# Kernel tuning notes

Measured on AMD Instinct MI355X. Metric: run time of the kernel, lower is better.

The kernel has to match this reference:

```python
"""Two-layer bidirectional hybrid encoder trunk.

Layer 0 (even): macaron half-step SwiGLU -> parallel head groups of
  [A] FNet Fourier mixing (real part of 2-D DFT over (positions, group channels))
  [B] chunked gMLP spatial gating (u * (W_s v + b) within 128-position chunks)
  sharing one combined input projection and one output projection -> macaron half-step SwiGLU.
Layer 1 (odd): macaron half-step SwiGLU -> [C] grouped-query attention with per-head
  RMS-normalised q/k and 2-D axial rotary positions (row = t // GRID_W, col = t % GRID_W),
  bidirectional, swept in 128-query blocks -> macaron half-step SwiGLU.
Final RMSNorm.

Input  x: (BATCH, SEQ, D_MODEL) float32
Output  : (BATCH, SEQ, D_MODEL)
"""
import jax, jax.numpy as jnp
from jax import lax

D_MODEL = 1024
BATCH = 1
SEQ = 16384
DEPTH = 2

GRID_W = 64
N_FOURIER_GROUPS = 4
FOURIER_GROUP_DIM = D_MODEL // 8
FOURIER_WIDTH = N_FOURIER_GROUPS * FOURIER_GROUP_DIM
CHUNK = 128
N_GATE_GROUPS = 4
GATE_GROUP_DIM = D_MODEL // 8
GATE_WIDTH = N_GATE_GROUPS * GATE_GROUP_DIM
AB_IN_WIDTH = FOURIER_WIDTH + 2 * GATE_WIDTH
AB_OUT_WIDTH = FOURIER_WIDTH + GATE_WIDTH
HEAD_DIM = 128
N_HEADS = D_MODEL // HEAD_DIM
N_KV_HEADS = 2
KV_GROUP = N_HEADS // N_KV_HEADS
QKV_WIDTH = (N_HEADS + 2 * N_KV_HEADS) * HEAD_DIM
Q_BLOCK = 128
ROPE_THETA = 10000.0
ROPE_FREQS_PER_AXIS = HEAD_DIM // 4
D_FF = ((8 * D_MODEL // 3 + 255) // 256) * 256
EPS = 1e-6
N_EVEN = (DEPTH + 1) // 2
N_ODD = DEPTH // 2


def rmsnorm(x, g):
    xf = x.astype(jnp.float32)
    y = xf * lax.rsqrt(jnp.mean(xf * xf, axis=-1, keepdims=True) + EPS)
    return (y * g.astype(jnp.float32)).astype(x.dtype)


def swiglu(h, w_gate, w_up, w_down):
    return (jax.nn.silu(h @ w_gate) * (h @ w_up)) @ w_down


def fourier_gating_mixer(h, w_in, v_norm, w_s, b_s, w_out):
    """Parallel head groups: FNet Fourier groups + chunked gMLP spatial-gating groups."""
    B, S, _ = h.shape
    z = h @ w_in
    f = z[..., :FOURIER_WIDTH].reshape(B, S, N_FOURIER_GROUPS, FOURIER_GROUP_DIM)
    f = jnp.fft.fft2(f.astype(jnp.float32), axes=(1, 3), norm="ortho").real
    f = f.astype(h.dtype).reshape(B, S, FOURIER_WIDTH)
    uv = jax.nn.gelu(z[..., FOURIER_WIDTH:])
    u = uv[..., :GATE_WIDTH]
    v = rmsnorm(uv[..., GATE_WIDTH:].reshape(B, S, N_GATE_GROUPS, GATE_GROUP_DIM), v_norm)
    vc = v.reshape(B, S // CHUNK, CHUNK, N_GATE_GROUPS, GATE_GROUP_DIM)
    s = jnp.einsum('gpq,bcqgd->bcpgd', w_s, vc) + b_s.T[None, None, :, :, None]
    gated = u * s.reshape(B, S, GATE_WIDTH)
    return jnp.concatenate([f, gated], axis=-1) @ w_out


def axial_rope_tables(S):
    rows = S // GRID_W
    row_idx = jnp.broadcast_to(jnp.arange(rows)[:, None], (rows, GRID_W)).reshape(S)
    col_idx = jnp.broadcast_to(jnp.arange(GRID_W)[None, :], (rows, GRID_W)).reshape(S)
    inv_freq = ROPE_THETA ** (-jnp.arange(ROPE_FREQS_PER_AXIS, dtype=jnp.float32) / ROPE_FREQS_PER_AXIS)
    ang = jnp.concatenate([row_idx.astype(jnp.float32)[:, None] * inv_freq[None, :],
                           col_idx.astype(jnp.float32)[:, None] * inv_freq[None, :]], axis=-1)
    return jnp.cos(ang), jnp.sin(ang)


def apply_rope(x, cos, sin):
    B, S, H, D = x.shape
    xp = x.astype(jnp.float32).reshape(B, S, H, D // 2, 2)
    x0, x1 = xp[..., 0], xp[..., 1]
    c = cos[None, :, None, :]
    s = sin[None, :, None, :]
    y = jnp.stack([x0 * c - x1 * s, x0 * s + x1 * c], axis=-1)
    return y.reshape(B, S, H, D).astype(x.dtype)


def axial_gqa(h, w_qkv, q_norm, k_norm, w_o):
    B, S, _ = h.shape
    qkv = h @ w_qkv
    q = qkv[..., :N_HEADS * HEAD_DIM].reshape(B, S, N_HEADS, HEAD_DIM)
    k = qkv[..., N_HEADS * HEAD_DIM:(N_HEADS + N_KV_HEADS) * HEAD_DIM].reshape(B, S, N_KV_HEADS, HEAD_DIM)
    v = qkv[..., (N_HEADS + N_KV_HEADS) * HEAD_DIM:].reshape(B, S, N_KV_HEADS, HEAD_DIM)
    cos, sin = axial_rope_tables(S)
    q = apply_rope(rmsnorm(q, q_norm), cos, sin) * (HEAD_DIM ** -0.5)
    k = apply_rope(rmsnorm(k, k_norm), cos, sin)
    nb = S // Q_BLOCK
    qb = q.reshape(B, nb, Q_BLOCK, N_KV_HEADS, KV_GROUP, HEAD_DIM).transpose(1, 0, 2, 3, 4, 5)

    def block(q_blk):
        sc = jnp.einsum('bqkgd,bskd->bkgqs', q_blk, k, preferred_element_type=jnp.float32)
        p = jax.nn.softmax(sc, axis=-1)
        return jnp.einsum('bkgqs,bskd->bqkgd', p.astype(v.dtype), v)

    o = lax.map(block, qb)
    o = o.transpose(1, 0, 2, 3, 4, 5).reshape(B, S, N_HEADS * HEAD_DIM)
    return o @ w_o


def setup_inputs(seed: int = 0) -> dict:
    key = jax.random.key(seed)
    ks = jax.random.split(key, 24)
    f32 = jnp.float32

    def w(k, shape, fan_in):
        return jax.random.normal(k, shape, f32) * (fan_in ** -0.5)

    def gain(k, shape):
        return 1.0 + 0.02 * jax.random.normal(k, shape, f32)

    return {
        "x": jax.random.normal(ks[0], (BATCH, SEQ, D_MODEL), f32),
        "ffn1_norm": gain(ks[1], (DEPTH, D_MODEL)),
        "ffn1_w_gate": w(ks[2], (DEPTH, D_MODEL, D_FF), D_MODEL),
        "ffn1_w_up": w(ks[3], (DEPTH, D_MODEL, D_FF), D_MODEL),
        "ffn1_w_down": w(ks[4], (DEPTH, D_FF, D_MODEL), D_FF),
        "mix_norm": gain(ks[5], (DEPTH, D_MODEL)),
        "ab_w_in": w(ks[6], (N_EVEN, D_MODEL, AB_IN_WIDTH), D_MODEL),
        "ab_v_norm": gain(ks[7], (N_EVEN, N_GATE_GROUPS, GATE_GROUP_DIM)),
        "ab_w_s": w(ks[8], (N_EVEN, N_GATE_GROUPS, CHUNK, CHUNK), CHUNK),
        "ab_b_s": gain(ks[9], (N_EVEN, N_GATE_GROUPS, CHUNK)),
        "ab_w_out": w(ks[10], (N_EVEN, AB_OUT_WIDTH, D_MODEL), AB_OUT_WIDTH),
        "attn_w_qkv": w(ks[11], (N_ODD, D_MODEL, QKV_WIDTH), D_MODEL),
        "attn_q_norm": gain(ks[12], (N_ODD, HEAD_DIM)),
        "attn_k_norm": gain(ks[13], (N_ODD, HEAD_DIM)),
        "attn_w_o": w(ks[14], (N_ODD, N_HEADS * HEAD_DIM, D_MODEL), N_HEADS * HEAD_DIM),
        "ffn2_norm": gain(ks[15], (DEPTH, D_MODEL)),
        "ffn2_w_gate": w(ks[16], (DEPTH, D_MODEL, D_FF), D_MODEL),
        "ffn2_w_up": w(ks[17], (DEPTH, D_MODEL, D_FF), D_MODEL),
        "ffn2_w_down": w(ks[18], (DEPTH, D_FF, D_MODEL), D_FF),
        "final_norm": gain(ks[19], (D_MODEL,)),
    }


def reference(x, ffn1_norm, ffn1_w_gate, ffn1_w_up, ffn1_w_down, mix_norm,
              ab_w_in, ab_v_norm, ab_w_s, ab_b_s, ab_w_out,
              attn_w_qkv, attn_q_norm, attn_k_norm, attn_w_o,
              ffn2_norm, ffn2_w_gate, ffn2_w_up, ffn2_w_down, final_norm):
    for layer in range(DEPTH):
        x = x + 0.5 * swiglu(rmsnorm(x, ffn1_norm[layer]), ffn1_w_gate[layer],
                             ffn1_w_up[layer], ffn1_w_down[layer])
        h = rmsnorm(x, mix_norm[layer])
        i = layer // 2
        if layer % 2 == 0:
            x = x + fourier_gating_mixer(h, ab_w_in[i], ab_v_norm[i], ab_w_s[i],
                                         ab_b_s[i], ab_w_out[i])
        else:
            x = x + axial_gqa(h, attn_w_qkv[i], attn_q_norm[i], attn_k_norm[i], attn_w_o[i])
        x = x + 0.5 * swiglu(rmsnorm(x, ffn2_norm[layer]), ffn2_w_gate[layer],
                             ffn2_w_up[layer], ffn2_w_down[layer])
    return rmsnorm(x, final_norm)
```

## Files before the change

kernel.hip:

```cpp
#include <hip/hip_runtime.h>
#include <hip/hip_bf16.h>
#include <cstdio>
#include <cstdint>
#include <cmath>
#define MK_MODE 0
#define MK_OPT_MASK 0x7f
namespace pg8 {
#define PG8_LAS __attribute__((address_space(3)))
typedef unsigned short bf16_t;
typedef short bf16x8 __attribute__((ext_vector_type(8)));
typedef float f32x4 __attribute__((ext_vector_type(4)));
typedef unsigned u32x4 __attribute__((ext_vector_type(4)));
typedef unsigned u32x2 __attribute__((ext_vector_type(2)));
constexpr int BM = 256, BK = 64, HALF = 128, HTB = HALF * BK * 2  , STAGE_BYTES = 8 * HTB, NXCD = 8, WGM = 8;

__host__ __device__ __forceinline__ int lds_byte(int r, int c) { const int st = (r >> 4) * 2 + (c >> 5), rr = r & 15, cc = c & 31, ob = rr * 64 + cc * 2; return st * 1024 + (ob ^ (((ob >> 9) & 1) << 5)); }
__host__ __device__ __forceinline__ void stage_rc(int b, int& R, int& C) { const int st = b / 1024, sb = b % 1024, swz = sb ^ (((sb >> 9) & 1) << 5); R = (st >> 1) * 16 + swz / 64; C = (st & 1) * 32 + (swz % 64) / 2; }
__host__ __device__ __forceinline__ int perm32(int rho) { const int n = rho >> 4, i = rho & 15; return 8 * (i >> 2) + 4 * n + (i & 3); }

struct Unit { int pm, pn; };
struct Gemm { const bf16_t* A; const bf16_t* Bt; int M, N, K; };

struct StaticOrder {
    int nM, nN, nwg, G, c;
    __host__ __device__ void init(int M, int N, int G_, int c_) { nM = M / BM; nN = N / BM; nwg = nM * nN; G = G_; c = c_; }
    __host__ __device__ bool next(int i, Unit& u) const {
        const long L = (long)i * G + c; if (L >= nwg) return false;
        int wgid = (int)L; { const int q = nwg / NXCD, r = nwg % NXCD, xcd = wgid % NXCD, off = wgid / NXCD; wgid = (xcd < r ? xcd * (q + 1) : r * (q + 1) + (xcd - r) * q) + off; }
        const int nig = WGM * nN, gid = wgid / nig, fm = gid * WGM, gsz = (nM - fm) < WGM ? (nM - fm) : WGM;
        u.pm = fm + ((wgid % nig) % gsz); u.pn = (wgid % nig) / gsz; return true;
    }
    __device__ __forceinline__ void a_ready(const Unit&) const {}
    __device__ __forceinline__ void done(const Unit&) const {}
};

__device__ __forceinline__ unsigned cvt_pk_bf16(float lo, float hi) { unsigned r; asm volatile("v_cvt_pk_bf16_f32 %0, %1, %2" : "=v"(r) : "v"(lo), "v"(hi)); return r; }
constexpr float RMS_EPS = 1e-6f;
__device__ __forceinline__ float silu_f(float x) { return x * __builtin_amdgcn_rcpf(1.0f + __builtin_amdgcn_exp2f(-1.4426950408889634f * x)); }
__device__ __forceinline__ float gelu_f(float x) { const float t = x * (1.0f + 0.044715f * x * x); return x * __builtin_amdgcn_rcpf(1.0f + __builtin_amdgcn_exp2f(-2.302208198f * t)); }

struct EpiGU {
    static constexpr bool PERM = true, AFTER_DRAIN = false;
    bf16_t* act; int ldc; const float* rowss; float inv_d;
    __device__ __forceinline__ void operator()(const f32x4 (&acc)[2][2][4][2], const Unit& u, int wr, int wc, int fr, int fq) const {
        const int row0 = u.pm * BM + wr * 64 + fr, col0 = u.pn * HALF + wc * 32 + 8 * fq;
#pragma unroll
        for (int ai = 0; ai < 2; ++ai)
#pragma unroll
            for (int m = 0; m < 4; ++m) { const int row = row0 + ai * HALF + m * 16; const float r = __builtin_amdgcn_rsqf(rowss[row] * inv_d + RMS_EPS);
                float o[8];
#pragma unroll
                for (int n = 0; n < 2; ++n)
#pragma unroll
                    for (int e = 0; e < 4; ++e) o[4 * n + e] = silu_f(acc[ai][0][m][n][e] * r) * (acc[ai][1][m][n][e] * r);
                u32x4 w; w.x = cvt_pk_bf16(o[0], o[1]); w.y = cvt_pk_bf16(o[2], o[3]); w.z = cvt_pk_bf16(o[4], o[5]); w.w = cvt_pk_bf16(o[6], o[7]);
                *(u32x4*)(act + (size_t)row * ldc + col0) = w; asm volatile("" ::: "memory"); }
    }
};
struct EpiRes {
    static constexpr bool PERM = false, AFTER_DRAIN = false;
    const float* xin; float* xout; bf16_t* xb; float* ss_out; float alpha;
    __device__ __forceinline__ void operator()(const f32x4 (&acc)[2][2][4][2], const Unit& u, int wr, int wc, int fr, int fq) const {
        const int row0 = u.pm * BM + wr * 64 + fr, col0 = u.pn * BM + wc * 32 + 4 * fq;
#pragma unroll
        for (int ai = 0; ai < 2; ++ai)
#pragma unroll
            for (int m = 0; m < 4; ++m) { const int row = row0 + ai * HALF + m * 16; const size_t off = (size_t)row * 1024 + col0; float ss = 0.f;
                f32x4 old[2][2];
#pragma unroll
                for (int bj = 0; bj < 2; ++bj)
#pragma unroll
                    for (int n = 0; n < 2; ++n) old[bj][n] = *(const f32x4*)(xin + off + bj * HALF + n * 16);
#pragma unroll
                for (int bj = 0; bj < 2; ++bj)
#pragma unroll
                    for (int n = 0; n < 2; ++n) { const f32x4 v = old[bj][n] + acc[ai][bj][m][n] * alpha; *(f32x4*)(xout + off + bj * HALF + n * 16) = v;
                        u32x2 w; w.x = cvt_pk_bf16(v[0], v[1]); w.y = cvt_pk_bf16(v[2], v[3]); *(u32x2*)(xb + off + bj * HALF + n * 16) = w;
                        ss += (v[0] * v[0] + v[1] * v[1]) + (v[2] * v[2] + v[3] * v[3]); }
                ss += __shfl_xor(ss, 16); ss += __shfl_xor(ss, 32);
                if (fq == 0) atomicAdd(ss_out + row, ss);
                asm volatile("" ::: "memory"); }
    }
};
struct EpiRoute {
    static constexpr bool PERM = true, AFTER_DRAIN = false;
    bf16_t* d0; bf16_t* d1; size_t d12; int ld1; int act_from; const float* rowss; float inv_d;
    __device__ __forceinline__ void operator()(const f32x4 (&acc)[2][2][4][2], const Unit& u, int wr, int wc, int fr, int fq) const {
        const int row0 = u.pm * BM + wr * 64 + fr; const int pn = u.pn;
        bf16_t* base = pn < 4 ? d0 + pn * BM : d1 + (size_t)(pn - 4) * d12; const int ld = pn < 4 ? 1024 : ld1; const bool act = pn >= act_from;
        const int col0 = wc * 32 + 8 * fq;
#pragma unroll
        for (int ai = 0; ai < 2; ++ai)
#pragma unroll
            for (int m = 0; m < 4; ++m) { const int row = row0 + ai * HALF + m * 16; const float r = __builtin_amdgcn_rsqf(rowss[row] * inv_d + RMS_EPS);
                bf16_t* rowp = base + (size_t)row * ld + col0;
#pragma unroll
                for (int bj = 0; bj < 2; ++bj) { float o[8];
#pragma unroll
                    for (int n = 0; n < 2; ++n)
#pragma unroll
                        for (int e = 0; e < 4; ++e) o[4 * n + e] = acc[ai][bj][m][n][e] * r;
                    if (act) {
#pragma unroll
                        for (int e = 0; e < 8; ++e) o[e] = gelu_f(o[e]); }
                    u32x4 w; w.x = cvt_pk_bf16(o[0], o[1]); w.y = cvt_pk_bf16(o[2], o[3]); w.z = cvt_pk_bf16(o[4], o[5]); w.w = cvt_pk_bf16(o[6], o[7]);
                    *(u32x4*)(rowp + bj * HALF) = w; } asm volatile("" ::: "memory"); }
    }
};
template <class Epi, class Sched, bool ALIGN_EPI = false, bool SP2 = false>
__device__ __forceinline__ void gemm_phase(PG8_LAS unsigned char* lds, const Gemm g, const Sched& S, const Epi& E) {
    int tid_ = threadIdx.x; asm volatile("" : "+v"(tid_));
    const int tid = tid_, wid = __builtin_amdgcn_readfirstlane(tid >> 6), lane = tid & 63, wr = wid >> 2, wc = wid & 3, fr = lane & 15, fq = lane >> 4;
    const int K = g.K, nt = K / BK;
    unsigned voffA[2], voffB[2];
#pragma unroll
    for (int i = 0; i < 2; ++i) { int R, C; stage_rc(tid * 16 + i * 8192, R, C); const int Rb = Epi::PERM ? ((R & ~31) + perm32(R & 31)) : R;
        voffA[i] = (unsigned)(R * K + C) * 2u; voffB[i] = (unsigned)(Rb * K + C) * 2u; }
    const size_t kstep = (size_t)(BK * 2);
    const size_t hstep = (size_t)HALF * K * 2;
    const size_t tstep = 2 * hstep;
    const unsigned ldsw = (unsigned)wid * 1024u;
    const int aoff = lds_byte(wr * 64 + fr, fq * 8), boff = lds_byte(wc * 32 + fr, fq * 8);
#define PG8_SA(b, h) (((b) * 2 + (h)) * HTB)
#define PG8_SB(b, h) ((4 + (b) * 2 + (h)) * HTB)
#define PG8_STAGE(bufoff, gbase, voff) do { _Pragma("unroll") for (int _i = 0; _i < 2; ++_i) \
        __builtin_amdgcn_global_load_lds((const unsigned*)((const char*)(gbase) + (voff)[_i]), (PG8_LAS unsigned*)(lds + (bufoff) + ldsw + _i * 8192), 16, 0, 0); } while (0)
#define PG8_LDA(dst, b, h) do { _Pragma("unroll") for (int m = 0; m < 4; ++m) _Pragma("unroll") for (int k = 0; k < 2; ++k) dst[m][k] = *(const PG8_LAS bf16x8*)(lds + PG8_SA(b, h) + aoff + m * 2048 + k * 1024); } while (0)
#define PG8_LDB(dst, b, h) do { _Pragma("unroll") for (int n = 0; n < 2; ++n) _Pragma("unroll") for (int k = 0; k < 2; ++k) dst[n][k] = *(const PG8_LAS bf16x8*)(lds + PG8_SB(b, h) + boff + n * 2048 + k * 1024); } while (0)
#define PG8_MMA(ai, bj, At, Bt) do { __builtin_amdgcn_s_setprio(1); _Pragma("unroll") for (int m = 0; m < 4; ++m) _Pragma("unroll") for (int n = 0; n < 2; ++n) _Pragma("unroll") for (int k = 0; k < 2; ++k) \
        acc[ai][bj][m][n] = __builtin_amdgcn_mfma_f32_16x16x32_bf16(Bt[n][k], At[m][k], acc[ai][bj][m][n], 0, 0, 0); __builtin_amdgcn_s_setprio(0); } while (0)
#define PG8_WAIT_V(n) asm volatile("s_waitcnt vmcnt(" #n ")" ::: "memory")
#define PG8_WAIT_L(n) asm volatile("s_waitcnt lgkmcnt(" #n ")" ::: "memory")
#define PG8_BAR __builtin_amdgcn_s_barrier()
#define PG8_SCHED __builtin_amdgcn_sched_barrier(0)
    Unit cur, nxt; int ui = 0;
    if (!S.next(0, cur)) return;
    f32x4 acc[2][2][4][2];
#pragma unroll
    for (int a = 0; a < 2; ++a)
#pragma unroll
        for (int b = 0; b < 2; ++b)
#pragma unroll
            for (int m = 0; m < 4; ++m)
#pragma unroll
                for (int n = 0; n < 2; ++n) acc[a][b][m][n] = (f32x4){0.f, 0.f, 0.f, 0.f};
    bf16x8 At[4][2], B0[2][2], B1[2][2];
    const char* cA = (const char*)g.A + (size_t)cur.pm * tstep; const char* cB = (const char*)g.Bt + (size_t)cur.pn * tstep;
    S.a_ready(cur);
    if constexpr (SP2) {
        PG8_STAGE(PG8_SB(0, 0), cB, voffB); PG8_STAGE(PG8_SB(0, 1), cB + hstep, voffB); PG8_STAGE(PG8_SA(0, 0), cA, voffA); PG8_STAGE(PG8_SA(0, 1), cA + hstep, voffA);
        if (wr == 1) PG8_BAR;
        PG8_WAIT_V(2); PG8_BAR;
        PG8_STAGE(PG8_SB(1, 0), cB + kstep, voffB); PG8_STAGE(PG8_SA(1, 0), cA + kstep, voffA); PG8_STAGE(PG8_SB(1, 1), cB + hstep + kstep, voffB);
        PG8_WAIT_V(6); PG8_BAR;
    } else {
        PG8_STAGE(PG8_SB(0, 0), cB, voffB); PG8_STAGE(PG8_SA(0, 0), cA, voffA); PG8_STAGE(PG8_SB(0, 1), cB + hstep, voffB); PG8_STAGE(PG8_SA(0, 1), cA + hstep, voffA);
        if (wr == 1) PG8_BAR;
        PG8_WAIT_V(4); PG8_BAR;
        PG8_STAGE(PG8_SB(1, 0), cB + kstep, voffB); PG8_STAGE(PG8_SA(1, 0), cA + kstep, voffA); PG8_STAGE(PG8_SB(1, 1), cB + hstep + kstep, voffB);
        PG8_WAIT_V(6); PG8_BAR;
    }
    for (;;) {
        const bool has_next = S.next(ui + 1, nxt);
        const char* nA = has_next ? (const char*)g.A + (size_t)nxt.pm * tstep : cA; const char* nB = has_next ? (const char*)g.Bt + (size_t)nxt.pn * tstep : cB;
        for (int t = 0; t < nt; t += 2) {
            const bool last = (t == nt - 2);
            const char* a1 = cA + (size_t)(t + 1) * kstep;
            const char* a2 = last ? nA : cA + (size_t)(t + 2) * kstep; const char* b2 = last ? nB : cB + (size_t)(t + 2) * kstep;
            const char* a3 = a2 + kstep; const char* b3 = b2 + kstep;
            if (last && has_next) S.a_ready(nxt);
            if constexpr (SP2) {
            PG8_LDB(B0, 0, 0); PG8_LDB(B1, 0, 1); PG8_SCHED; PG8_LDA(At, 0, 0); PG8_STAGE(PG8_SA(1, 1), a1 + hstep, voffA);
            PG8_WAIT_V(8); PG8_WAIT_L(0); PG8_BAR; PG8_MMA(0, 0, At, B0); PG8_MMA(0, 1, At, B1); PG8_BAR; PG8_SCHED;
            PG8_LDA(At, 0, 1); PG8_STAGE(PG8_SB(0, 0), b2, voffB); PG8_STAGE(PG8_SB(0, 1), b2 + hstep, voffB); PG8_STAGE(PG8_SA(0, 0), a2, voffA);
            PG8_WAIT_V(8); PG8_WAIT_L(0); PG8_BAR; PG8_MMA(1, 0, At, B0); PG8_MMA(1, 1, At, B1); PG8_BAR; PG8_SCHED;
            PG8_LDB(B0, 1, 0); PG8_LDB(B1, 1, 1); PG8_SCHED; PG8_LDA(At, 1, 0); PG8_STAGE(PG8_SA(0, 1), a2 + hstep, voffA);
            PG8_WAIT_V(8); PG8_WAIT_L(0); PG8_BAR; PG8_MMA(0, 0, At, B0); PG8_MMA(0, 1, At, B1); PG8_BAR; PG8_SCHED;
            PG8_LDA(At, 1, 1); PG8_STAGE(PG8_SB(1, 0), b3, voffB); PG8_STAGE(PG8_SB(1, 1), b3 + hstep, voffB); PG8_STAGE(PG8_SA(1, 0), a3, voffA);
            PG8_WAIT_V(8); PG8_WAIT_L(0); PG8_BAR; PG8_MMA(1, 0, At, B0); PG8_MMA(1, 1, At, B1); PG8_BAR; PG8_SCHED;
            } else {
            PG8_LDB(B0, 0, 0); PG8_SCHED; PG8_LDA(At, 0, 0); PG8_STAGE(PG8_SA(1, 1), a1 + hstep, voffA);
            PG8_WAIT_L(8); PG8_BAR; PG8_WAIT_L(0); PG8_MMA(0, 0, At, B0); PG8_BAR; PG8_SCHED;
            PG8_LDB(B1, 0, 1); PG8_STAGE(PG8_SB(0, 0), b2, voffB);
            PG8_BAR; PG8_WAIT_L(0); PG8_MMA(0, 1, At, B1); PG8_BAR;
            PG8_LDA(At, 0, 1); PG8_STAGE(PG8_SA(0, 0), a2, voffA);
            PG8_BAR; PG8_WAIT_L(0); PG8_MMA(1, 0, At, B0); PG8_BAR; PG8_SCHED;
            PG8_STAGE(PG8_SB(0, 1), b2 + hstep, voffB);
            PG8_WAIT_V(6); PG8_BAR; PG8_MMA(1, 1, At, B1); PG8_BAR;
            PG8_LDB(B0, 1, 0); PG8_SCHED; PG8_LDA(At, 1, 0); PG8_STAGE(PG8_SA(0, 1), a2 + hstep, voffA);
            PG8_WAIT_L(8); PG8_BAR; PG8_WAIT_L(0); PG8_MMA(0, 0, At, B0); PG8_BAR; PG8_SCHED;
            PG8_LDB(B1, 1, 1); PG8_STAGE(PG8_SB(1, 0), b3, voffB);
            PG8_BAR; PG8_WAIT_L(0); PG8_MMA(0, 1, At, B1); PG8_BAR;
            PG8_LDA(At, 1, 1); PG8_STAGE(PG8_SA(1, 0), a3, voffA);
            PG8_BAR; PG8_WAIT_L(0); PG8_MMA(1, 0, At, B0); PG8_BAR; PG8_SCHED;
            PG8_STAGE(PG8_SB(1, 1), b3 + hstep, voffB);
            PG8_WAIT_V(6); PG8_BAR; PG8_MMA(1, 1, At, B1); PG8_BAR;
            }
        }
        if constexpr (ALIGN_EPI) { if (wr == 0) PG8_BAR; }
        if constexpr (!Epi::AFTER_DRAIN) { E(acc, cur, wr, wc, fr, fq); S.done(cur); }
        if (!has_next) break;
#pragma unroll
        for (int a = 0; a < 2; ++a)
#pragma unroll
            for (int b = 0; b < 2; ++b)
#pragma unroll
                for (int m = 0; m < 4; ++m)
#pragma unroll
                    for (int n = 0; n < 2; ++n) acc[a][b][m][n] = (f32x4){0.f, 0.f, 0.f, 0.f};
        cur = nxt; cA = nA; cB = nB; ++ui;
        if constexpr (ALIGN_EPI) { if (wr == 1) PG8_BAR; }
    }
    PG8_WAIT_V(0);
    if constexpr (!ALIGN_EPI) { if (wr == 0) PG8_BAR; }
    PG8_BAR;
    if constexpr (Epi::AFTER_DRAIN) { E.fused(acc, cur, wr, wc, fr, fq, lds, wid, lane); S.done(cur); }
#undef PG8_SA
#undef PG8_SB
#undef PG8_STAGE
#undef PG8_LDA
#undef PG8_LDB
#undef PG8_MMA
#undef PG8_WAIT_V
#undef PG8_WAIT_L
#undef PG8_BAR
#undef PG8_SCHED
}
}
namespace att {
using bf16 = __hip_bfloat16;
constexpr int   D = 128, NW = 8, QBLK = 32, KVBLK = 64;
constexpr float SCALE = 0.088388347648318440f;
constexpr float THR = 8.f;
constexpr int SDEPTH = 2;
constexpr int LDQ = 1024, LDK = 256, LDO = 1024;
constexpr size_t SHM_V = KVBLK * D * 2, SHM_K = KVBLK * D * 2, SHM_ATTN = 2 * SHM_V + 2 * SHM_K + NW * 64 * 4;

using bf16x8 = __attribute__((ext_vector_type(8))) short;
using s16x4  = __attribute__((ext_vector_type(4))) short;
using f32x16 = __attribute__((ext_vector_type(16))) float;
using u32x4  = __attribute__((ext_vector_type(4))) unsigned;
#define KSWZ(row, colB) ((row) * 256 + ((colB) ^ (((row) & 7) << 4)))
#define SBAR() __builtin_amdgcn_sched_barrier(0)
__device__ __forceinline__ int crow(int r, int hi) { return (r & 3) + 8 * (r >> 2) + 4 * hi; }
__device__ __forceinline__ unsigned cvtpk(float lo, float hi) { unsigned r; asm volatile("v_cvt_pk_bf16_f32 %0, %1, %2" : "=v"(r) : "v"(lo), "v"(hi)); return r; }
__device__ __forceinline__ unsigned short f2bf(float f) { return (unsigned short)(cvtpk(f, 0.f) & 0xffffu); }
__device__ __forceinline__ float bf2f(unsigned short h) { return __uint_as_float((unsigned)h << 16); }

__device__ __forceinline__ void partialSM(f32x16& p0, f32x16& p1, float& m_reg, float& mn, float& alpha) {
  constexpr float C = SCALE * 1.4426950408889634f;
  float pmax = p0[0]; for (int r = 1; r < 16; ++r) pmax = fmaxf(pmax, p0[r]); for (int r = 0; r < 16; ++r) pmax = fmaxf(pmax, p1[r]);
  { auto rr = __builtin_amdgcn_permlane32_swap(__float_as_uint(pmax), __float_as_uint(pmax), false, false);
    pmax = fmaxf(__uint_as_float(rr[0]), __uint_as_float(rr[1])); }
  if (__builtin_expect(__all(pmax - m_reg <= THR / SCALE), 1)) { mn = m_reg; alpha = 1.f; }
  else { mn = fmaxf(m_reg, pmax); alpha = __builtin_amdgcn_exp2f((m_reg - mn) * C); m_reg = mn; }
  float mnC = -mn * C;
  for (int r = 0; r < 16; ++r) p0[r] = fmaf(p0[r], C, mnC); for (int r = 0; r < 16; ++r) p1[r] = fmaf(p1[r], C, mnC);
  for (int r = 0; r < 16; ++r) p0[r] = __builtin_amdgcn_exp2f(p0[r]);
}
__device__ __forceinline__ void finishSM(f32x16& p0, f32x16& p1, float alpha, float& l_reg, bf16x8& pa0, bf16x8& pa1, bf16x8& pa2, bf16x8& pa3) {
  for (int r = 0; r < 16; ++r) p1[r] = __builtin_amdgcn_exp2f(p1[r]);
  float ps = 0; for (int r = 0; r < 16; ++r) ps += p0[r]; for (int r = 0; r < 16; ++r) ps += p1[r];
  { auto rr = __builtin_amdgcn_permlane32_swap(__float_as_uint(ps), __float_as_uint(ps), false, false);
    ps = __uint_as_float(rr[0]) + __uint_as_float(rr[1]); }
  l_reg = l_reg * alpha + ps;
#define PK4(P, BASE, OUT) do { unsigned a0 = cvtpk(P[BASE + 0], P[BASE + 1]), a1 = cvtpk(P[BASE + 2], P[BASE + 3]);   \
    unsigned b0 = cvtpk(P[BASE + 4], P[BASE + 5]), b1 = cvtpk(P[BASE + 6], P[BASE + 7]);                              \
    auto r0 = __builtin_amdgcn_permlane32_swap(a0, b0, false, false); auto r1 = __builtin_amdgcn_permlane32_swap(a1, b1, false, false); \
    u32x4 w = {r0[0], r1[0], r0[1], r1[1]}; OUT = *reinterpret_cast<bf16x8*>(&w); } while (0)
  PK4(p0, 0, pa0); PK4(p0, 8, pa1); PK4(p1, 0, pa2); PK4(p1, 8, pa3);
#undef PK4
}
__device__ __forceinline__ void qkt(f32x16& p0, f32x16& p1, const bf16* Ks, const bf16x8* qr, int r32, int hi) {
  p0 = f32x16{}; p1 = f32x16{};
  for (int d0 = 0; d0 < 8; ++d0) { int cb = (d0 * 16 + hi * 8) * 2;
    bf16x8 b0 = *reinterpret_cast<const bf16x8*>((const char*)Ks + KSWZ(r32, cb));
    bf16x8 b1 = *reinterpret_cast<const bf16x8*>((const char*)Ks + KSWZ(32 + r32, cb));
    p0 = __builtin_amdgcn_mfma_f32_32x32x16_bf16(b0, qr[d0], p0, 0, 0, 0);
    p1 = __builtin_amdgcn_mfma_f32_32x32x16_bf16(b1, qr[d0], p1, 0, 0, 0); }
}
__device__ __forceinline__ int v_st(int k, int c) { const int kk = (k & ~0xC) | ((k & 4) << 1) | ((k & 8) >> 1); return ((kk >> 3) * 4 + (c >> 5)) * 512 + ((kk & 7) * 32 + (c & 31)) * 2; }
__device__ __forceinline__ int v_rd_base(int lane) { return ((lane & 3) << 3) | (((lane >> 2) & 3) << 6) | (((lane >> 4) & 1) << 5) | (((lane >> 5) & 1) << 8); }
constexpr int v_rd_off(int d0, int ks, int half) { return d0 * 512 + ks * 4096 + half * 2048; }
template <int OFF> __device__ __forceinline__ s16x4 tr_read(int vb) {
  s16x4 r; asm volatile("ds_read_b64_tr_b16 %0, %1 offset:%2" : "=&v"(r) : "v"(vb), "i"(OFF) : "memory"); return r;
}
template <int D0> __device__ __forceinline__ void pv_one(f32x16& od, int vb, bf16x8 pa0, bf16x8 pa1, bf16x8 pa2, bf16x8 pa3) {
  const s16x4 l0 = tr_read<v_rd_off(D0, 0, 0)>(vb), h0 = tr_read<v_rd_off(D0, 0, 1)>(vb), l1 = tr_read<v_rd_off(D0, 1, 0)>(vb), h1 = tr_read<v_rd_off(D0, 1, 1)>(vb);
  const s16x4 l2 = tr_read<v_rd_off(D0, 2, 0)>(vb), h2 = tr_read<v_rd_off(D0, 2, 1)>(vb), l3 = tr_read<v_rd_off(D0, 3, 0)>(vb), h3 = tr_read<v_rd_off(D0, 3, 1)>(vb);
  asm volatile("s_waitcnt lgkmcnt(0)" ::: "memory"); SBAR();
#define PK(L, H) (bf16x8){L[0], L[1], L[2], L[3], H[0], H[1], H[2], H[3]}
  od = __builtin_amdgcn_mfma_f32_32x32x16_bf16(pa0, PK(l0, h0), od, 0, 0, 0);
  od = __builtin_amdgcn_mfma_f32_32x32x16_bf16(pa1, PK(l1, h1), od, 0, 0, 0);
  od = __builtin_amdgcn_mfma_f32_32x32x16_bf16(pa2, PK(l2, h2), od, 0, 0, 0);
  od = __builtin_amdgcn_mfma_f32_32x32x16_bf16(pa3, PK(l3, h3), od, 0, 0, 0);
#undef PK
}
__device__ __forceinline__ void pv_d0(f32x16* o, int vb, bf16x8 pa0, bf16x8 pa1, bf16x8 pa2, bf16x8 pa3) {
  pv_one<0>(o[0], vb, pa0, pa1, pa2, pa3); pv_one<1>(o[1], vb, pa0, pa1, pa2, pa3); pv_one<2>(o[2], vb, pa0, pa1, pa2, pa3); pv_one<3>(o[3], vb, pa0, pa1, pa2, pa3);
}

__device__ __forceinline__ void attn_dense_body(const bf16* Qb, const bf16* __restrict__ Kh, const bf16* __restrict__ Vh, bf16* Ob, int seq, char* lds) {
  int tid_ = threadIdx.x; asm volatile("" : "+v"(tid_));
  const int tid = tid_, wid = tid >> 6, lane = tid & 63, r32 = lane & 31, hi = lane >> 5;
  bf16* V_lds = (bf16*)lds; bf16* K_lds = (bf16*)(lds + 2 * SHM_V);
  float* ws = (float*)(lds + 2 * SHM_V + 2 * SHM_K) + wid * 64; float* li_l = ws; float* al_l = ws + 32;
  float m_reg = -1e30f, l_reg = 0; f32x16 o[4] = {}; bf16x8 qr[8];
  const bf16* Qw = Qb + (long)(wid * QBLK + r32) * LDQ + hi * 8;
#pragma unroll
  for (int d0 = 0; d0 < 8; ++d0) qr[d0] = *reinterpret_cast<const bf16x8*>(Qw + d0 * 16);
  const int sr = tid >> 4, sc = (tid & 15) * 8, vst0 = v_st(sr, sc), vst1 = v_st(32 + sr, sc);
  const int vb0 = (int)(uintptr_t)V_lds + v_rd_base(lane);
  struct { bf16x8 vs0, vs1, ks0, ks1; } sr_[SDEPTH];
#define SLOAD(i, k0) do { sr_[i].vs0 = *reinterpret_cast<const bf16x8*>(&Vh[(long)((k0) + sr) * LDK + sc]); sr_[i].vs1 = *reinterpret_cast<const bf16x8*>(&Vh[(long)((k0) + 32 + sr) * LDK + sc]); \
    sr_[i].ks0 = *reinterpret_cast<const bf16x8*>(&Kh[(long)((k0) + sr) * LDK + sc]); sr_[i].ks1 = *reinterpret_cast<const bf16x8*>(&Kh[(long)((k0) + 32 + sr) * LDK + sc]); } while (0)
#define SWRITE(b, i) do { *(bf16x8*)((char*)V_lds + (b) * SHM_V + vst0) = sr_[i].vs0;          \
    *(bf16x8*)((char*)V_lds + (b) * SHM_V + vst1) = sr_[i].vs1; int kc = sc * 2;               \
    *(bf16x8*)((char*)K_lds + (b) * SHM_K + KSWZ(sr, kc)) = sr_[i].ks0;                       \
    *(bf16x8*)((char*)K_lds + (b) * SHM_K + KSWZ(32 + sr, kc)) = sr_[i].ks1; } while (0)
#define SWAIT() do { asm volatile("s_waitcnt vmcnt(4)" ::: "memory"); } while (0)
#define RESC(a) do { if (__any((a) < 1.f)) { if (hi == 0) al_l[r32] = (a); asm volatile("s_waitcnt lgkmcnt(0)" ::: "memory"); \
    for (int d = 0; d < 4; ++d) for (int r = 0; r < 16; ++r) o[d][r] *= al_l[crow(r, hi)]; } } while (0)
  f32x16 pA0, pA1, pB0, pB1; float mnA, mnB, alA, alB; bf16x8 pa0, pa1, pa2, pa3; const int NT = seq / KVBLK;
  constexpr int SE = 0, SO = SDEPTH - 1;
  SLOAD(SE, 0); asm volatile("s_waitcnt vmcnt(0)" ::: "memory"); SWRITE(0, SE); __syncthreads();
  qkt(pA0, pA1, K_lds, qr, r32, hi); partialSM(pA0, pA1, m_reg, mnA, alA);
  SLOAD(SO, KVBLK); if (2 < NT) SLOAD(SE, 2 * KVBLK);
  SWAIT(); SWRITE(1, SO); __syncthreads();
  for (int j = 1; j + 1 < NT; j += 2) {
    SBAR(); qkt(pB0, pB1, (bf16*)((char*)K_lds + SHM_K), qr, r32, hi);
    finishSM(pA0, pA1, alA, l_reg, pa0, pa1, pa2, pa3); SBAR();
    SLOAD(SO, (j + SDEPTH) * KVBLK); SBAR();
    pv_d0(o, vb0, pa0, pa1, pa2, pa3); partialSM(pB0, pB1, m_reg, mnB, alB);
    __syncthreads(); SWAIT(); SWRITE(0, SE);
    RESC(alB); __syncthreads();
    SBAR(); qkt(pA0, pA1, K_lds, qr, r32, hi);
    finishSM(pB0, pB1, alB, l_reg, pa0, pa1, pa2, pa3); SBAR();
    if (j + 3 < NT) SLOAD(SE, (j + 1 + SDEPTH) * KVBLK); SBAR();
    pv_d0(o, vb0 + (int)SHM_V, pa0, pa1, pa2, pa3); partialSM(pA0, pA1, m_reg, mnA, alA);
    __syncthreads(); SWAIT(); SWRITE(1, SO);
    RESC(alA); __syncthreads();
  }
  SBAR(); qkt(pB0, pB1, (bf16*)((char*)K_lds + SHM_K), qr, r32, hi);
  finishSM(pA0, pA1, alA, l_reg, pa0, pa1, pa2, pa3); SBAR();
  pv_d0(o, vb0, pa0, pa1, pa2, pa3); partialSM(pB0, pB1, m_reg, mnB, alB);
  __syncthreads(); RESC(alB);
  finishSM(pB0, pB1, alB, l_reg, pa0, pa1, pa2, pa3); SBAR();
  pv_d0(o, vb0 + (int)SHM_V, pa0, pa1, pa2, pa3);
  if (hi == 0) li_l[r32] = l_reg; asm volatile("s_waitcnt lgkmcnt(0)" ::: "memory");
  float rli[16];
#pragma unroll
  for (int r = 0; r < 16; ++r) rli[r] = __builtin_amdgcn_rcpf(li_l[crow(r, hi)]);
  unsigned short* Ow = (unsigned short*)Ob + (long)(wid * QBLK) * LDO;
#pragma unroll
  for (int r = 0; r < 16; ++r) { int orow = crow(r, hi);
    for (int d0 = 0; d0 < 4; ++d0) Ow[(long)orow * LDO + d0 * 32 + r32] = f2bf(o[d0][r] * rli[r]); }
  __syncthreads();
#undef SLOAD
#undef SWRITE
#undef SWAIT
#undef RESC
}
}
constexpr int NWAVES = 8;
constexpr int M = 16384, D = 1024, FF = 2816, NGU = 2 * FF, NIN = 1536, NQKV = 1536;
constexpr size_t MiB = 1u << 20;
constexpr size_t WS_CTL = 0, CTL_ZERO_BYTES = 1 * MiB;
constexpr size_t WS_ROWSS = 128 * 1024;
constexpr size_t WS_TAB = 1 * MiB;
constexpr size_t TAB_ROPE = WS_TAB;
constexpr size_t TAB_TW = WS_TAB + 96 * 1024;
constexpr size_t TAB_P1 = WS_TAB + 224 * 1024;
constexpr size_t TAB_P2 = WS_TAB + 288 * 1024;
constexpr size_t TAB_WS = WS_TAB + 416 * 1024;
constexpr size_t WS_WGU = 2 * MiB;
constexpr size_t WS_WD = WS_WGU + 44 * MiB;
constexpr size_t WS_WIN = WS_WD + 22 * MiB;
constexpr size_t WS_WOUT = WS_WIN + 3 * MiB;
constexpr size_t WS_WQKV = WS_WOUT + 2 * MiB;
constexpr size_t WS_WO = WS_WQKV + 3 * MiB;
constexpr size_t WS_XB = WS_WO + 2 * MiB;
constexpr size_t WS_ACT = WS_XB + 32 * MiB;
constexpr size_t WS_AB = WS_ACT, WS_GV = WS_ACT + 32 * MiB, WS_BT = WS_ACT + 48 * MiB;
constexpr size_t WS_QB = WS_ACT, WS_KB = WS_ACT + 32 * MiB, WS_VB = WS_ACT + 40 * MiB;
constexpr size_t WS_END = WS_ACT + 88 * MiB;
static_assert(WS_XB == 78 * MiB && WS_END <= 256 * MiB && WS_BT + 32 * MiB <= WS_END, "d_ws map");
constexpr int CW_TMO = 0, CW_BAR = 4096;
constexpr int RING_BYTES = 131072, LDSCTL_OFF = RING_BYTES, MISC_OFF = LDSCTL_OFF + 320, LDS_BYTES = 147456;

#define GAS __attribute__((address_space(1)))
#define LAS __attribute__((address_space(3)))
typedef unsigned short bf16;
typedef unsigned v4u __attribute__((ext_vector_type(4)));
typedef float f32x4 __attribute__((ext_vector_type(4)));
typedef short bf16x8 __attribute__((ext_vector_type(8)));
typedef float f32x16 __attribute__((ext_vector_type(16)));
typedef GAS unsigned gu32;
#define RLX_AGENT __ATOMIC_RELAXED, __HIP_MEMORY_SCOPE_AGENT
#define LDS_WAIT() asm volatile("s_waitcnt lgkmcnt(0)" ::: "memory")
#define VM_WAIT() asm volatile("s_waitcnt vmcnt(0)" ::: "memory")
__device__ __forceinline__ unsigned f2bf(float f) { unsigned u = __builtin_bit_cast(unsigned, f); return (u + 0x7fffu + ((u >> 16) & 1u)) >> 16; }
__device__ __forceinline__ unsigned pk2(float lo, float hi) { return f2bf(lo) | (f2bf(hi) << 16); }
__device__ __forceinline__ float bf2f(unsigned h) { return __uint_as_float(h << 16); }

#define XB_TMO      128
#define XB_XCNT(j)  (256  + 64 * (j))
#define XB_XSUB(j)  (1280 + 64 * (j))
#define XB_XGEN(j)  (2304 + 64 * (j))
#define XB_TOP      3328
#define XB_TOPGEN   3392
#define XCD_BAR_WORDS 3456
#define XB_SPIN_CAP (1u << 18)

__device__ __forceinline__ unsigned xb_ld(unsigned* p)              { return __hip_atomic_load(p, __ATOMIC_RELAXED, __HIP_MEMORY_SCOPE_AGENT); }
__device__ __forceinline__ unsigned xb_add(unsigned* p, unsigned v) { return __hip_atomic_fetch_add(p, v, __ATOMIC_RELAXED, __HIP_MEMORY_SCOPE_AGENT); }
__device__ __forceinline__ unsigned xb_xcc_id() { return (unsigned)__builtin_amdgcn_s_getreg((3 << 11) | 20) & 0xFu; }
#define XB_SPIN(cond, bar) do { unsigned _sp = 0; while (cond) { __builtin_amdgcn_s_sleep(1); \
    if ((++_sp & 255u) == 0u) { if (xb_ld(&(bar)[XB_TMO])) break; if (_sp > XB_SPIN_CAP) { atomicAdd(&(bar)[XB_TMO], 1u); break; } } } } while (0)

struct XcdBarrier {
    unsigned* bar; unsigned x;
    volatile LAS unsigned* st;
};

__device__ __forceinline__ XcdBarrier xcd_barrier_post(unsigned* bar, volatile LAS unsigned* st) {
    XcdBarrier b; b.bar = bar; b.x = xb_xcc_id(); b.st = st;
    if (threadIdx.x == 0) (void)xb_add(&bar[XB_XCNT(b.x)], 1u);
    return b;
}
__device__ __forceinline__ void xcd_barrier_complete(unsigned* bar, unsigned x, unsigned& nloc, unsigned& nx) {
    const unsigned G = gridDim.x * gridDim.y * gridDim.z;
    unsigned sum, cnt, mine, sp = 0u;
    for (;;) {
        sum = 0u; cnt = 0u; mine = 0u;
#pragma unroll
        for (unsigned j = 0; j < 16; ++j) { const unsigned c = xb_ld(&bar[XB_XCNT(j)]); sum += c; cnt += (c > 0u) ? 1u : 0u; mine = (j == x) ? c : mine; }
        if (sum == G) break;
        __builtin_amdgcn_s_sleep(1);
        if ((++sp & 255u) == 0u) { if (xb_ld(&bar[XB_TMO])) break; if (sp > XB_SPIN_CAP) { atomicAdd(&bar[XB_TMO], 1u); break; } }
    }
    nloc = mine > 0u ? mine : 1u; nx = cnt > 0u ? cnt : 1u;
}

__device__ __forceinline__ void xcd_barrier(const XcdBarrier& b) {
    asm volatile("s_waitcnt vmcnt(0)" ::: "memory");
    __syncthreads();
    if (threadIdx.x == 0) {
        unsigned* bar = b.bar;
        __builtin_amdgcn_s_waitcnt(0);
        unsigned nloc = b.st[0], nx = b.st[1];
        if (nloc == 0u) { xcd_barrier_complete(bar, b.x, nloc, nx); b.st[0] = nloc; b.st[1] = nx; }
        const unsigned old = xb_add(&bar[XB_XSUB(b.x)], 1u);
        const unsigned gen = old / nloc;
        if (old + 1u == (gen + 1u) * nloc) {
            __builtin_amdgcn_fence(__ATOMIC_RELEASE, "agent");
            asm volatile("s_waitcnt vmcnt(0)" ::: "memory");
            const unsigned og = xb_add(&bar[XB_TOP], 1u);
            const unsigned tg = og / nx;
            if (og + 1u == (tg + 1u) * nx) xb_add(&bar[XB_TOPGEN], 1u);
            else XB_SPIN(xb_ld(&bar[XB_TOPGEN]) == tg, bar);
            __builtin_amdgcn_fence(__ATOMIC_ACQUIRE, "agent");
            xb_add(&bar[XB_XGEN(b.x)], 1u);
            asm volatile("s_waitcnt vmcnt(0)" ::: "memory");
        } else {
            XB_SPIN(xb_ld(&bar[XB_XGEN(b.x)]) == gen, bar);
            __builtin_amdgcn_fence(__ATOMIC_ACQUIRE, "agent");
            asm volatile("s_waitcnt vmcnt(0)" ::: "memory");
        }
    }
    __syncthreads();
}


struct Args { const float* in[20]; float* out; unsigned char* ws; const float* xsrc; int ph_lo, ph_hi, li, ss_idx; };
struct Frame {
    LAS unsigned char* lds; int tid, lane, wave, vcu, G;
    float* out; unsigned char* ws;
};
#ifndef MK_PHASES
#define MK_PHASES 0x3ffff
#endif
__device__ __forceinline__ float wave_sum(float v) {
#pragma unroll
    for (int o = 1; o < 64; o <<= 1) v += __shfl_xor(v, o);
    return v;
}
template <class Src>
__device__ __forceinline__ void p0_titem(Src src, bf16* dst, int dld, LAS float* scr, int lane) {
#pragma unroll 8
    for (int i = 0; i < 32; ++i) { const int kk = 2 * i + (lane >> 5); scr[kk * 33 + (lane & 31)] = src(kk, lane & 31); }
    LDS_WAIT(); asm volatile("" ::: "memory");
    const int c = lane & 7;
#pragma unroll
    for (int j = 0; j < 4; ++j) { const int n = (lane >> 3) + 8 * j; const LAS float* s = scr + (8 * c) * 33 + n;
        v4u o; o.x = pk2(s[0 * 33], s[1 * 33]); o.y = pk2(s[2 * 33], s[3 * 33]); o.z = pk2(s[4 * 33], s[5 * 33]); o.w = pk2(s[6 * 33], s[7 * 33]);
        *(GAS v4u*)(dst + (size_t)n * dld + 8 * c) = o; }
    LDS_WAIT(); asm volatile("" ::: "memory");
}
__device__ __forceinline__ void p0_plain(const float* W, int ldw, int N, const float* gain, bf16* dst, int dld, int gu_half  , LAS float* scr, int item, int lane) {
    const int nblk = N / 32, kb = item / nblk, nb = item % nblk, k0 = 64 * kb, n0 = 32 * nb;
    const int drow0 = gu_half < 0 ? n0 : 256 * (n0 >> 7) + 128 * gu_half + (n0 & 127);
    const float* Wp = W + (size_t)k0 * ldw + n0; const float* gp = gain ? gain + k0 : nullptr;
    p0_titem([=](int kk, int nn) { const float w = Wp[(size_t)kk * ldw + nn]; return gp ? w * gp[kk] : w; }, dst + (size_t)drow0 * dld + k0, dld, scr, lane);
}
__device__ __forceinline__ void p0_prologue(Frame& F, const Args& A) {
    LAS float* scr = (LAS float*)(F.lds + F.wave * 16384);
    const int gw = F.vcu * NWAVES + F.wave, NGW = F.G * NWAVES, lane = F.lane;
    unsigned char* ws = F.ws;
    LAS float* ctab = scr + 64 * 33 + 16;
    { float s, c; sincospif((float)lane / 64.f, &s, &c); ctab[lane] = c; sincospif((float)(lane + 64) / 64.f, &s, &c); ctab[lane + 64] = c; }
    LDS_WAIT();
    constexpr int I_G = 16 * 88, I_D = 44 * 32, I_F = 3 * I_G;
    constexpr int I_INUV = 16 * 32, I_OUTG = 8 * 32, I_OUTF = 8 * 32, I_QKV = 16 * 48, I_O = 16 * 32, I_FOLD = 128 * 4 * 2;
    constexpr int NITEMS = 4 * I_F + I_INUV + I_OUTG + I_OUTF + I_QKV + I_O + I_FOLD;
    for (int it = gw; it < NITEMS; it += NGW) {
        int r = it;
        if (r < 4 * I_F) { const int f = r / I_F; r -= f * I_F; const int L = f >> 1, second = f & 1;
            const float* gn = A.in[second ? 15 : 1] + L * D; const float* wg = A.in[second ? 16 : 2] + (size_t)L * D * FF; const float* wu = A.in[second ? 17 : 3] + (size_t)L * D * FF; const float* wd = A.in[second ? 18 : 4] + (size_t)L * D * FF;
            bf16* wgu = (bf16*)(ws + WS_WGU) + (size_t)f * NGU * D; bf16* wdt = (bf16*)(ws + WS_WD) + (size_t)f * D * FF;
            if (r < I_G) { p0_plain(wg, FF, FF, gn, wgu, D, 0, scr, r, lane); continue; } r -= I_G;
            if (r < I_G) { p0_plain(wu, FF, FF, gn, wgu, D, 1, scr, r, lane); continue; } r -= I_G;
            p0_plain(wd, D, D, nullptr, wdt, FF, -1, scr, r, lane); continue; }
        r -= 4 * I_F;
        if (r < I_INUV) { p0_plain(A.in[6] + 512, NIN, 1024, A.in[5], (bf16*)(ws + WS_WIN) + (size_t)512 * D, D, -1, scr, r, lane); continue; } r -= I_INUV;
        if (r < I_OUTG) { p0_plain(A.in[10] + (size_t)512 * D, D, D, nullptr, (bf16*)(ws + WS_WOUT) + 512, D, -1, scr, r, lane); continue; } r -= I_OUTG;
        if (r < I_OUTF) {
            const int nblk = D / 32, kb = r / nblk, nb = r % nblk, k0 = 64 * kb, n0 = 32 * nb; const float* wo = A.in[10]; const float sc = 6.9053396600248786e-4f;
            p0_titem([=](int kk, int nn) { const int kp = k0 + kk, g = kp >> 7, c = kp & 127; const float* w = wo + (size_t)(g * 128) * D + n0 + nn;
                    float v; if (c == 0) v = w[0]; else if (c == 64) v = w[(size_t)64 * D]; else if (c < 64) v = w[(size_t)c * D] + w[(size_t)(128 - c) * D]; else { const int j = c - 64; v = w[(size_t)(128 - j) * D] - w[(size_t)j * D]; }
                    return v * sc; }, (bf16*)(ws + WS_WOUT) + (size_t)n0 * D + k0, D, scr, lane);
            continue; }
        r -= I_OUTF;
        if (r < I_QKV) { p0_plain(A.in[11], NQKV, NQKV, A.in[5] + D, (bf16*)(ws + WS_WQKV), D, -1, scr, r, lane); continue; } r -= I_QKV;
        if (r < I_O) { p0_plain(A.in[14], D, D, nullptr, (bf16*)(ws + WS_WO), D, -1, scr, r, lane); continue; } r -= I_O;
        {
            const int kb = r >> 3, g = (r >> 1) & 3, ch = r & 1, k0 = 8 * kb, c = 64 * ch + lane;
            const int f = c <= 64 ? c : c - 64, ph = c <= 64 ? 0 : 32;
            const float* wi = A.in[6] + (size_t)k0 * NIN + g * 128; float a[8] = {0.f, 0.f, 0.f, 0.f, 0.f, 0.f, 0.f, 0.f};
            for (int d = 0; d < 128; ++d) { const float dm = ctab[(d * f - ph) & 127];
#pragma unroll
                for (int j = 0; j < 8; ++j) a[j] = fmaf(wi[(size_t)j * NIN + d], dm, a[j]); }
            const float* gn = A.in[5] + k0;
            v4u o; o.x = pk2(a[0] * gn[0], a[1] * gn[1]); o.y = pk2(a[2] * gn[2], a[3] * gn[3]); o.z = pk2(a[4] * gn[4], a[5] * gn[5]); o.w = pk2(a[6] * gn[6], a[7] * gn[7]);
            *(GAS v4u*)((bf16*)(ws + WS_WIN) + (size_t)(g * 128 + c) * D + k0) = o; }
    }
    const int gt = gw * 64 + lane, NGT = NGW * 64;
    for (int i = gt; i < 320 * 32; i += NGT) { const int p = i >> 5, j = i & 31; const float pos = (float)(p < 256 ? p : p - 256); const float inv = powf(10000.f, -(float)j / 32.f); const float ang = pos * inv;
        float2 cs; cs.x = cosf(ang); cs.y = sinf(ang); ((float2*)(ws + TAB_ROPE))[i] = cs; }
    for (int i = gt; i < 128 * 128; i += NGT) { const int n2 = i >> 7, k1 = i & 127; float s, c; sincospif((float)(n2 * k1) / 8192.f, &s, &c); float2 cs; cs.x = c; cs.y = s; ((float2*)(ws + TAB_TW))[i] = cs; }
    for (int i = gt; i < 256 * 128; i += NGT) { const int row = i >> 7, n1 = i & 127, k1 = row >> 1; float s, c; sincospif((float)((n1 * k1) & 127) / 64.f, &s, &c);
        ((bf16*)(ws + TAB_P1))[i] = (bf16)f2bf((row & 1) ? -s : c); }
    for (int i = gt; i < 256 * 256; i += NGT) { const int row = i >> 8, kk = i & 255, k2 = row >> 1, n2 = kk & 127; float s, c; sincospif((float)((n2 * k2) & 127) / 64.f, &s, &c);
        const float v = (row & 1) ? (kk < 128 ? s : -c) : (kk < 128 ? c : s); ((bf16*)(ws + TAB_P2))[i] = (bf16)f2bf(v); }
    for (int i = gt; i < 4 * 128 * 128; i += NGT) ((bf16*)(ws + TAB_WS))[i] = (bf16)f2bf(A.in[8][i]);
}
__device__ __forceinline__ void refresh_rows(Frame& F, const float* X, float* ss) {
    const int gw = F.vcu * NWAVES + F.wave, NGW = F.G * NWAVES;
    for (int m = gw; m < M; m += NGW) { const GAS f32x4* xr = (const GAS f32x4*)(X + (size_t)m * D) + F.lane; f32x4 v[4]; float s = 0.f;
#pragma unroll
        for (int j = 0; j < 4; ++j) { v[j] = xr[64 * j]; s += (v[j].x * v[j].x + v[j].y * v[j].y) + (v[j].z * v[j].z + v[j].w * v[j].w); }
        s = wave_sum(s); if (F.lane == 0) ss[m] = s;
        GAS unsigned long long* o8 = (GAS unsigned long long*)((bf16*)(F.ws + WS_XB) + (size_t)m * D) + F.lane;
#pragma unroll
        for (int j = 0; j < 4; ++j) o8[64 * j] = (unsigned long long)pk2(v[j].x, v[j].y) | ((unsigned long long)pk2(v[j].z, v[j].w) << 32); }
}
__device__ __forceinline__ void final_rows(Frame& F, const float* ss, const float* g) {
    const int gw = F.vcu * NWAVES + F.wave, NGW = F.G * NWAVES;
    for (int m = gw; m < M; m += NGW) { GAS f32x4* xr = (GAS f32x4*)(F.out + (size_t)m * D) + F.lane; const float r = __builtin_amdgcn_rsqf(ss[m] * (1.f / D) + 1e-6f);
#pragma unroll
        for (int j = 0; j < 4; ++j) { const f32x4 gv = ((const GAS f32x4*)g)[64 * j + F.lane]; xr[64 * j] = xr[64 * j] * r * gv; } }
}
__device__ __forceinline__ void rope_rows(Frame& F, const Args& A) {
    const int gw = F.vcu * NWAVES + F.wave, NGW = F.G * NWAVES, lane = F.lane;
    const float2* rt = (const float2*)(F.ws + TAB_ROPE);
    for (int it = gw; it < M * 10; it += NGW) { const int t = it / 10, h = it - t * 10;
        unsigned* p = h < 8 ? (unsigned*)((bf16*)(F.ws + WS_QB) + (size_t)t * 1024 + h * 128) + lane : (unsigned*)((bf16*)(F.ws + WS_KB) + (size_t)t * 256 + (h - 8) * 128) + lane;
        const float* g = h < 8 ? A.in[12] : A.in[13];
        const unsigned w = *p; float x0 = bf2f(w & 0xffffu), x1 = bf2f(w >> 16);
        const float rs = __builtin_amdgcn_rsqf(wave_sum(x0 * x0 + x1 * x1) * (1.f / 128.f) + 1e-6f);
        x0 = x0 * rs * g[2 * lane]; x1 = x1 * rs * g[2 * lane + 1];
        const float2 cs = lane < 32 ? rt[(t >> 6) * 32 + lane] : rt[(256 + (t & 63)) * 32 + lane - 32];
        *p = pk2(x0 * cs.x - x1 * cs.y, x0 * cs.y + x1 * cs.x); }
}
__device__ __forceinline__ void pv_stage(const bf16* src, size_t rstride, int nrows, char* lds, int tid) {
    const int sr = tid >> 4, sc = (tid & 15) * 8;
    for (int r = sr; r < nrows; r += 32) { const bf16x8 v = *(const bf16x8*)(src + (size_t)r * rstride + sc);
        *(bf16x8*)(lds + (r >> 6) * 16384 + att::v_st(r & 63, sc)) = v; }
}
__device__ __forceinline__ void fourier1_phase(Frame& F) {
    char* lds = (char*)F.lds; const int tid = F.tid, w = F.wave, lane = F.lane, r32 = lane & 31, hi = lane >> 5;
    const bf16* P1 = (const bf16*)(F.ws + TAB_P1); const bf16* AB = (const bf16*)(F.ws + WS_AB); bf16* BT = (bf16*)(F.ws + WS_BT); const float2* TW = (const float2*)(F.ws + TAB_TW);
    bf16x8 pa[8];
#pragma unroll
    for (int ks = 0; ks < 8; ++ks) pa[ks] = *(const bf16x8*)(P1 + (size_t)(32 * w + r32) * 128 + 16 * ks + 8 * hi);
    const int vb = (int)(uintptr_t)lds + att::v_rd_base(lane);
    for (int it = F.vcu; it < 512; it += F.G) { const int n2 = it >> 2, cb = it & 3;
        __syncthreads();
        pv_stage(AB + (size_t)n2 * 1024 + cb * 128, (size_t)128 * 1024, 128, lds, tid);
        __syncthreads();
        f32x16 o[4] = {};
        att::pv_d0(o, vb, pa[0], pa[1], pa[2], pa[3]); att::pv_d0(o, vb + 16384, pa[4], pa[5], pa[6], pa[7]);
#pragma unroll
        for (int t = 0; t < 8; ++t) { const int k1 = (32 * w + att::crow(2 * t, hi)) >> 1; const float2 cs = TW[n2 * 128 + k1];
            bf16* dr = BT + ((size_t)(k1 * 2) * 128 + n2) * 512 + cb * 128 + r32; bf16* di = dr + (size_t)128 * 512;
#pragma unroll
            for (int d0 = 0; d0 < 4; ++d0) { const float re = o[d0][2 * t], im = o[d0][2 * t + 1];
                dr[d0 * 32] = (bf16)f2bf(re * cs.x + im * cs.y); di[d0 * 32] = (bf16)f2bf(im * cs.x - re * cs.y); } }
    }
}
__device__ __forceinline__ void fourier2_phase(Frame& F) {
    char* lds = (char*)F.lds; const int tid = F.tid, w = F.wave, lane = F.lane, r32 = lane & 31, hi = lane >> 5;
    const bf16* P2 = (const bf16*)(F.ws + TAB_P2); bf16* AB = (bf16*)(F.ws + WS_AB); const bf16* BT = (const bf16*)(F.ws + WS_BT);
    bf16x8 pa[16];
#pragma unroll
    for (int ks = 0; ks < 16; ++ks) pa[ks] = *(const bf16x8*)(P2 + (size_t)(32 * w + r32) * 256 + 16 * ks + 8 * hi);
    const int vb = (int)(uintptr_t)lds + att::v_rd_base(lane);
    for (int it = F.vcu; it < 512; it += F.G) { const int k1 = it >> 2, cb = it & 3;
        __syncthreads();
        pv_stage(BT + (size_t)k1 * 256 * 512 + cb * 128, 512, 256, lds, tid);
        __syncthreads();
        f32x16 o[4] = {};
        att::pv_d0(o, vb, pa[0], pa[1], pa[2], pa[3]); att::pv_d0(o, vb + 16384, pa[4], pa[5], pa[6], pa[7]);
        att::pv_d0(o, vb + 32768, pa[8], pa[9], pa[10], pa[11]); att::pv_d0(o, vb + 49152, pa[12], pa[13], pa[14], pa[15]);
#pragma unroll
        for (int t = 0; t < 8; ++t) { const int k2 = (32 * w + att::crow(2 * t, hi)) >> 1; bf16* dst = AB + (size_t)(k1 + 128 * k2) * 1024 + cb * 128 + r32;
#pragma unroll
            for (int d0 = 0; d0 < 4; ++d0) { const int c = 32 * d0 + r32; dst[d0 * 32] = (bf16)f2bf(c <= 64 ? o[d0][2 * t] : o[d0][2 * t + 1]); } }
    }
}
__device__ __forceinline__ void gate_phase(Frame& F, const Args& A) {
    char* lds = (char*)F.lds; const int tid = F.tid, w = F.wave, lane = F.lane, r32 = lane & 31, hi = lane >> 5;
    const bf16* WS = (const bf16*)(F.ws + TAB_WS); bf16* AB = (bf16*)(F.ws + WS_AB); const bf16* GV = (const bf16*)(F.ws + WS_GV);
    const int vb = (int)(uintptr_t)lds + att::v_rd_base(lane); const int rb = w & 3, ch = w >> 2;
    const int sr = tid >> 4, sc = (tid & 15) * 8;
    for (int it = F.vcu; it < 512; it += F.G) { const int c = it >> 2, g = it & 3;
        __syncthreads();
        {
            const float* vn = A.in[7] + g * 128 + sc; float gn[8];
#pragma unroll
            for (int j = 0; j < 8; ++j) gn[j] = vn[j];
#pragma unroll
            for (int p = 0; p < 4; ++p) { const int r = sr + 32 * p; const bf16x8 v = *(const bf16x8*)(GV + (size_t)(128 * c + r) * 512 + g * 128 + sc); float x[8]; float s = 0.f;
#pragma unroll
                for (int j = 0; j < 8; ++j) { x[j] = bf2f((unsigned short)v[j]); s += x[j] * x[j]; }
                s += __shfl_xor(s, 1); s += __shfl_xor(s, 2); s += __shfl_xor(s, 4); s += __shfl_xor(s, 8);
                const float rs = __builtin_amdgcn_rsqf(s * (1.f / 128.f) + 1e-6f);
                v4u o; o.x = pk2(x[0] * rs * gn[0], x[1] * rs * gn[1]); o.y = pk2(x[2] * rs * gn[2], x[3] * rs * gn[3]); o.z = pk2(x[4] * rs * gn[4], x[5] * rs * gn[5]); o.w = pk2(x[6] * rs * gn[6], x[7] * rs * gn[7]);
                *(v4u*)(lds + (r >> 6) * 16384 + att::v_st(r & 63, sc)) = o; } }
        bf16x8 pa[8];
#pragma unroll
        for (int ks = 0; ks < 8; ++ks) pa[ks] = *(const bf16x8*)(WS + (size_t)(g * 128 + 32 * rb + r32) * 128 + 16 * ks + 8 * hi);
        __syncthreads();
        f32x16 o[2] = {};
        if (ch == 0) { att::pv_one<0>(o[0], vb, pa[0], pa[1], pa[2], pa[3]); att::pv_one<1>(o[1], vb, pa[0], pa[1], pa[2], pa[3]);
                       att::pv_one<0>(o[0], vb + 16384, pa[4], pa[5], pa[6], pa[7]); att::pv_one<1>(o[1], vb + 16384, pa[4], pa[5], pa[6], pa[7]); }
        else         { att::pv_one<2>(o[0], vb, pa[0], pa[1], pa[2], pa[3]); att::pv_one<3>(o[1], vb, pa[0], pa[1], pa[2], pa[3]);
                       att::pv_one<2>(o[0], vb + 16384, pa[4], pa[5], pa[6], pa[7]); att::pv_one<3>(o[1], vb + 16384, pa[4], pa[5], pa[6], pa[7]); }
        const float* bs = A.in[9] + g * 128;
#pragma unroll
        for (int r = 0; r < 16; ++r) { const int p = 32 * rb + att::crow(r, hi); const float b = bs[p]; bf16* up = AB + (size_t)(128 * c + p) * 1024 + 512 + g * 128 + 64 * ch + r32;
#pragma unroll
            for (int dd = 0; dd < 2; ++dd) { const float u = bf2f(up[dd * 32]); up[dd * 32] = (bf16)f2bf(u * (o[dd][r] + b)); } }
    }
}
constexpr int N_PHASES = 18;
__device__ __forceinline__ float* rowss_ptr(unsigned char* ws, int k) { return (float*)(ws + WS_ROWSS) + (size_t)k * M; }

__global__ void __launch_bounds__(NWAVES * 64, 2) mk_fwd(Args args) {
    extern __shared__ __attribute__((aligned(16))) unsigned char lds[];
    Frame F;
    F.lds = (LAS unsigned char*)lds;
    F.tid = threadIdx.x; F.lane = F.tid & 63; F.wave = __builtin_amdgcn_readfirstlane(F.tid >> 6);
    F.G = gridDim.x; { const int bx = blockIdx.x; F.vcu = (F.G % 8 == 0) ? (bx % 8) * (F.G / 8) + bx / 8 : bx; }
    F.out = args.out; F.ws = args.ws;
    unsigned char* ws = args.ws;
    volatile LAS unsigned* MISC = (volatile LAS unsigned*)(F.lds + MISC_OFF);
    for (int u = F.tid; u < (LDS_BYTES - LDSCTL_OFF) / 4; u += NWAVES * 64) ((LAS unsigned*)(F.lds + LDSCTL_OFF))[u] = 0u;
    __syncthreads();
    const int lo = args.ph_lo, hi = args.ph_hi;
    XcdBarrier bar; bar.bar = (unsigned*)(ws + WS_CTL) + CW_BAR + args.li * XCD_BAR_WORDS; bar.x = 0; bar.st = nullptr;
    if (hi - lo > 1) bar = xcd_barrier_post((unsigned*)(ws + WS_CTL) + CW_BAR + args.li * XCD_BAR_WORDS, MISC + 8);

    for (int ph = lo; ph < hi; ++ph) {
        asm volatile("" : "+v"(F.tid), "+v"(F.lane));
        if (!((MK_PHASES >> ph) & 1)) {}
        else if (ph == 0) { p0_prologue(F, args); refresh_rows(F, args.xsrc, rowss_ptr(ws, args.ss_idx)); }
        else if (ph == 1 || ph == 7 || ph == 9 || ph == 15) {
            const int f = ph == 1 ? 0 : (ph == 7 ? 1 : (ph == 9 ? 2 : 3)); const int ssi = ph == 1 ? 0 : (ph == 7 ? 2 : (ph == 9 ? 3 : 5));
            pg8::Gemm g{(const bf16*)(ws + WS_XB), (const bf16*)(ws + WS_WGU) + (size_t)f * NGU * D, M, NGU, D}; pg8::StaticOrder S; S.init(M, NGU, F.G, (int)blockIdx.x);
            pg8::EpiGU E{(bf16*)(ws + WS_ACT), FF, rowss_ptr(ws, ssi), 1.f / D};
            pg8::gemm_phase<pg8::EpiGU, pg8::StaticOrder, true, true>(F.lds, g, S, E);
        }
        else if (ph == 2 || ph == 8 || ph == 10 || ph == 16 || ph == 6 || ph == 14) {
            const bool dn = !(ph == 6 || ph == 14); const int f = ph == 2 ? 0 : (ph == 8 ? 1 : (ph == 10 ? 2 : 3));
            const int sso = ph == 2 ? 1 : (ph == 6 ? 2 : (ph == 8 ? 3 : (ph == 10 ? 4 : (ph == 14 ? 5 : 6))));
            const bf16* A = dn ? (const bf16*)(ws + WS_ACT) : (ph == 6 ? (const bf16*)(ws + WS_AB) : (const bf16*)(ws + WS_QB));
            const bf16* Bt = dn ? (const bf16*)(ws + WS_WD) + (size_t)f * D * FF : (ph == 6 ? (const bf16*)(ws + WS_WOUT) : (const bf16*)(ws + WS_WO));
            pg8::Gemm g{A, Bt, M, D, dn ? FF : D}; pg8::StaticOrder S; S.init(M, D, F.G, (int)blockIdx.x);
            pg8::EpiRes E{(ph == 2 && args.ss_idx == 0) ? args.xsrc : F.out, F.out, (bf16*)(ws + WS_XB), rowss_ptr(ws, sso), dn ? 0.5f : 1.f};
            pg8::gemm_phase<pg8::EpiRes, pg8::StaticOrder, false, true>(F.lds, g, S, E);
        }
        else if (ph == 3 || ph == 11) {
            const bool l0 = ph == 3;
            pg8::Gemm g{(const bf16*)(ws + WS_XB), l0 ? (const bf16*)(ws + WS_WIN) : (const bf16*)(ws + WS_WQKV), M, 1536, D}; pg8::StaticOrder S; S.init(M, 1536, F.G, (int)blockIdx.x);
            pg8::EpiRoute E{(bf16*)(ws + WS_ACT), l0 ? (bf16*)(ws + WS_GV) : (bf16*)(ws + WS_KB), l0 ? (size_t)256 : (size_t)(WS_VB - WS_KB) / 2, l0 ? 512 : 256, l0 ? 2 : 99, rowss_ptr(ws, l0 ? 1 : 4), 1.f / D};
            pg8::gemm_phase<pg8::EpiRoute, pg8::StaticOrder, true, true>(F.lds, g, S, E);
        }
        else if (ph == 4) { fourier1_phase(F); gate_phase(F, args); }
        else if (ph == 5) { fourier2_phase(F); }
        else if (ph == 12) { rope_rows(F, args); }
        else if (ph == 13) {
            const int h = F.vcu >> 5, kvh = h >> 2; int seq = M; asm volatile("" : "+s"(seq));
#pragma unroll 1
            for (int i = 0; i < 2; ++i) { const int qb = 2 * (F.vcu & 31) + i;
                att::bf16* Q = (att::bf16*)(ws + WS_QB) + (size_t)qb * 256 * 1024 + h * 128;
                att::attn_dense_body(Q, (const att::bf16*)(ws + WS_KB) + kvh * 128, (const att::bf16*)(ws + WS_VB) + kvh * 128, Q, seq, (char*)lds); }
        }
        else if (ph == 17) { final_rows(F, rowss_ptr(ws, 6), args.in[19]); }
        if (ph + 1 < hi) xcd_barrier(bar);
    }
}

#ifndef MK_MODE
#define MK_MODE 0
#endif
#ifndef MK_OPT_MASK
#define MK_OPT_MASK 0x7f
#endif
static int mk_grid() {
    static int grid = 0;
    if (grid == 0) {
        int dev = 0, cus = 0, per_cu = 0;
        if (hipGetDevice(&dev) != hipSuccess || hipDeviceGetAttribute(&cus, hipDeviceAttributeMultiprocessorCount, dev) != hipSuccess) { fprintf(stderr, "kernel_launch: device query failed\n"); grid = -1; return grid; }
        if (hipFuncSetAttribute((const void*)mk_fwd, hipFuncAttributeMaxDynamicSharedMemorySize, LDS_BYTES) != hipSuccess) { fprintf(stderr, "kernel_launch: hipFuncSetAttribute failed\n"); grid = -1; return grid; }
        if (hipOccupancyMaxActiveBlocksPerMultiprocessor(&per_cu, (const void*)mk_fwd, NWAVES * 64, LDS_BYTES) != hipSuccess || per_cu < 1) { fprintf(stderr, "kernel_launch: occupancy query says %d blocks per CU\n", per_cu); (void)hipGetLastError(); per_cu = 1; }
        grid = cus;
        if (grid != 256) fprintf(stderr, "kernel_launch: %d CUs (built for 256)\n", grid);
    }
    return grid;
}
static void mk_launch(hipStream_t stream, Args a, int lo, int hi, int li, int grid) {
    a.ph_lo = lo; a.ph_hi = hi; a.li = li;
    if (hi - lo > 1) { void* params[] = {&a}; hipError_t e = hipLaunchCooperativeKernel((const void*)mk_fwd, dim3(grid), dim3(NWAVES * 64), params, LDS_BYTES, stream);
        if (e != hipSuccess) fprintf(stderr, "kernel_launch: cooperative launch failed: %s\n", hipGetErrorString(e)); }
    else { hipLaunchKernelGGL(mk_fwd, dim3(grid), dim3(NWAVES * 64), LDS_BYTES, stream, a);
        const hipError_t le = hipPeekAtLastError(); if (le != hipSuccess) fprintf(stderr, "kernel_launch: launch [%d,%d) failed: %s\n", lo, hi, hipGetErrorName(le)); }
}
extern "C" void kernel_launch(void* const* d_in, const int* in_sizes, int n_in, void* d_out, int out_size, void* d_ws, size_t ws_size, hipStream_t stream) {
    const int grid = mk_grid(); if (grid < 0) return;
    if (n_in != 20 || out_size != M * D || ws_size < WS_END) { fprintf(stderr, "kernel_launch: unexpected shapes (n_in %d out %d ws %zu)\n", n_in, out_size, ws_size); return; }
    Args a{};
    for (int i = 0; i < 20; ++i) a.in[i] = (const float*)d_in[i];
    a.out = (float*)d_out; a.ws = (unsigned char*)d_ws; a.xsrc = (const float*)d_in[0]; a.ss_idx = 0;
#if MK_MODE == 0
    (void)hipMemsetAsync((char*)d_ws + WS_CTL, 0, CTL_ZERO_BYTES, stream);
    mk_launch(stream, a, 0, N_PHASES, 0, grid);
#elif MK_MODE == 1
    (void)hipMemsetAsync((char*)d_ws + WS_CTL, 0, CTL_ZERO_BYTES, stream);
    for (int ph = 0; ph < N_PHASES; ++ph) mk_launch(stream, a, ph, ph + 1, 0, grid);
#else
    nv::setup();
    const float* const* in = (const float* const*)d_in; float* X = (float*)d_out; float* scr = (float*)d_ws; const size_t WFF = (size_t)D * FF;
    (void)hipMemcpyAsync(X, in[0], (size_t)M * D * 4, hipMemcpyDeviceToDevice, stream);
    const int sb_lo[7] = {1, 3, 7, 9, 11, 15, 17}, sb_hi[7] = {3, 7, 9, 11, 15, 17, 18};
    for (int sb = 0; sb < 7; ++sb) {
        if ((MK_OPT_MASK >> sb) & 1) {
            (void)hipMemsetAsync((char*)d_ws + WS_CTL, 0, CTL_ZERO_BYTES, stream);
            Args b = a; b.xsrc = X; b.ss_idx = sb; mk_launch(stream, b, 0, 1, 0, grid);
            for (int ph = sb_lo[sb]; ph < sb_hi[sb]; ++ph) mk_launch(stream, b, ph, ph + 1, 0, grid);
        } else switch (sb) {
            case 0: nv::ffn(stream, X, in[1], in[2], in[3], in[4], scr); break;
            case 1: nv::mix0(stream, X, in[5], in[6], in[7], in[8], in[9], in[10], scr); break;
            case 2: nv::ffn(stream, X, in[15], in[16], in[17], in[18], scr); break;
            case 3: nv::ffn(stream, X, in[1] + 1024, in[2] + WFF, in[3] + WFF, in[4] + WFF, scr); break;
            case 4: nv::mix1(stream, X, in[5] + 1024, in[11], in[12], in[13], in[14], scr); break;
            case 5: nv::ffn(stream, X, in[15] + 1024, in[16] + WFF, in[17] + WFF, in[18] + WFF, scr); break;
            case 6: nv::final_norm(stream, X, in[19]); break; }
    }
#endif
}
```

Before: 2.892 ms.

## Rewrite attention with buffer-to-LDS loads, static softmax bound, and phase replay hooks

After: 2.731 ms. -5.6%, faster.

```diff
diff --git a/kernel.hip b/kernel.hip
--- a/kernel.hip
+++ b/kernel.hip
@@ -5,6 +5,8 @@
 #include <cmath>
 #define MK_MODE 0
 #define MK_OPT_MASK 0x7f
+#define MK_REP_PH -1
+#define MK_REP_N 0
 namespace pg8 {
 #define PG8_LAS __attribute__((address_space(3)))
 typedef unsigned short bf16_t;
@@ -34,6 +36,7 @@
     __device__ __forceinline__ void done(const Unit&) const {}
 };
 
+__device__ __forceinline__ float shx(float v, int lane, int o) { return __builtin_bit_cast(float, __builtin_amdgcn_ds_bpermute((lane ^ o) << 2, __builtin_bit_cast(int, v))); }
 __device__ __forceinline__ unsigned cvt_pk_bf16(float lo, float hi) { unsigned r; asm volatile("v_cvt_pk_bf16_f32 %0, %1, %2" : "=v"(r) : "v"(lo), "v"(hi)); return r; }
 constexpr float RMS_EPS = 1e-6f;
 __device__ __forceinline__ float silu_f(float x) { return x * __builtin_amdgcn_rcpf(1.0f + __builtin_amdgcn_exp2f(-1.4426950408889634f * x)); }
@@ -59,7 +62,7 @@
 };
 struct EpiRes {
     static constexpr bool PERM = false, AFTER_DRAIN = false;
-    const float* xin; float* xout; bf16_t* xb; float* ss_out; float alpha;
+    const float* xin; float* xout; bf16_t* xb; float* ss_out; float alpha; int dry;
     __device__ __forceinline__ void operator()(const f32x4 (&acc)[2][2][4][2], const Unit& u, int wr, int wc, int fr, int fq) const {
         const int row0 = u.pm * BM + wr * 64 + fr, col0 = u.pn * BM + wc * 32 + 4 * fq;
 #pragma unroll
@@ -74,11 +77,11 @@
 #pragma unroll
                 for (int bj = 0; bj < 2; ++bj)
 #pragma unroll
-                    for (int n = 0; n < 2; ++n) { const f32x4 v = old[bj][n] + acc[ai][bj][m][n] * alpha; *(f32x4*)(xout + off + bj * HALF + n * 16) = v;
-                        u32x2 w; w.x = cvt_pk_bf16(v[0], v[1]); w.y = cvt_pk_bf16(v[2], v[3]); *(u32x2*)(xb + off + bj * HALF + n * 16) = w;
+                    for (int n = 0; n < 2; ++n) { const f32x4 v = old[bj][n] + acc[ai][bj][m][n] * alpha; if (!dry) *(f32x4*)(xout + off + bj * HALF + n * 16) = v;
+                        u32x2 w; w.x = cvt_pk_bf16(v[0], v[1]); w.y = cvt_pk_bf16(v[2], v[3]); if (!dry) *(u32x2*)(xb + off + bj * HALF + n * 16) = w;
                         ss += (v[0] * v[0] + v[1] * v[1]) + (v[2] * v[2] + v[3] * v[3]); }
-                ss += __shfl_xor(ss, 16); ss += __shfl_xor(ss, 32);
-                if (fq == 0) atomicAdd(ss_out + row, ss);
+                { const int ln = fq * 16 + fr; ss += shx(ss, ln, 16); ss += shx(ss, ln, 32); }
+                if (fq == 0 && !dry) atomicAdd(ss_out + row, ss);
                 asm volatile("" ::: "memory"); }
     }
 };
@@ -108,8 +111,7 @@
     }
 };
 template <class Epi, class Sched, bool ALIGN_EPI = false, bool SP2 = false>
-__device__ __forceinline__ void gemm_phase(PG8_LAS unsigned char* lds, const Gemm g, const Sched& S, const Epi& E) {
-    int tid_ = threadIdx.x; asm volatile("" : "+v"(tid_));
+__device__ __forceinline__ void gemm_phase(PG8_LAS unsigned char* lds, const Gemm g, const Sched& S, const Epi& E, int tid_) {
     const int tid = tid_, wid = __builtin_amdgcn_readfirstlane(tid >> 6), lane = tid & 63, wr = wid >> 2, wc = wid & 3, fr = lane & 15, fq = lane >> 4;
     const int K = g.K, nt = K / BK;
     unsigned voffA[2], voffB[2];
@@ -232,7 +234,10 @@
 constexpr int   D = 128, NW = 8, QBLK = 32, KVBLK = 64;
 constexpr float SCALE = 0.088388347648318440f;
 constexpr float THR = 8.f;
-constexpr int SDEPTH = 2;
+#ifndef ATT_SDEPTH
+#define ATT_SDEPTH 2
+#endif
+constexpr int SDEPTH = ATT_SDEPTH;
 constexpr int LDQ = 1024, LDK = 256, LDO = 1024;
 constexpr size_t SHM_V = KVBLK * D * 2, SHM_K = KVBLK * D * 2, SHM_ATTN = 2 * SHM_V + 2 * SHM_K + NW * 64 * 4;
 
@@ -241,24 +246,24 @@
 using f32x16 = __attribute__((ext_vector_type(16))) float;
 using u32x4  = __attribute__((ext_vector_type(4))) unsigned;
 #define KSWZ(row, colB) ((row) * 256 + ((colB) ^ (((row) & 7) << 4)))
+#define KSWZ16(row, colB) ((row) * 256 + ((colB) ^ (((row) & 15) << 4)))
 #define SBAR() __builtin_amdgcn_sched_barrier(0)
 __device__ __forceinline__ int crow(int r, int hi) { return (r & 3) + 8 * (r >> 2) + 4 * hi; }
 __device__ __forceinline__ unsigned cvtpk(float lo, float hi) { unsigned r; asm volatile("v_cvt_pk_bf16_f32 %0, %1, %2" : "=v"(r) : "v"(lo), "v"(hi)); return r; }
 __device__ __forceinline__ unsigned short f2bf(float f) { return (unsigned short)(cvtpk(f, 0.f) & 0xffffu); }
 __device__ __forceinline__ float bf2f(unsigned short h) { return __uint_as_float((unsigned)h << 16); }
 
-__device__ __forceinline__ void partialSM(f32x16& p0, f32x16& p1, float& m_reg, float& mn, float& alpha) {
-  constexpr float C = SCALE * 1.4426950408889634f;
+constexpr float THRL = 8.f * 1.4426950408889634f;
+__device__ __forceinline__ void partialSM_s(f32x16& p0, f32x16& p1, float& m_reg, float& mn, float& alpha) {
   float pmax = p0[0]; for (int r = 1; r < 16; ++r) pmax = fmaxf(pmax, p0[r]); for (int r = 0; r < 16; ++r) pmax = fmaxf(pmax, p1[r]);
   { auto rr = __builtin_amdgcn_permlane32_swap(__float_as_uint(pmax), __float_as_uint(pmax), false, false);
     pmax = fmaxf(__uint_as_float(rr[0]), __uint_as_float(rr[1])); }
-  if (__builtin_expect(__all(pmax - m_reg <= THR / SCALE), 1)) { mn = m_reg; alpha = 1.f; }
-  else { mn = fmaxf(m_reg, pmax); alpha = __builtin_amdgcn_exp2f((m_reg - mn) * C); m_reg = mn; }
-  float mnC = -mn * C;
-  for (int r = 0; r < 16; ++r) p0[r] = fmaf(p0[r], C, mnC); for (int r = 0; r < 16; ++r) p1[r] = fmaf(p1[r], C, mnC);
+  if (__builtin_expect(__all(pmax - m_reg <= THRL), 1)) { mn = m_reg; alpha = 1.f; }
+  else { mn = fmaxf(m_reg, pmax); alpha = __builtin_amdgcn_exp2f(m_reg - mn); m_reg = mn; }
+  for (int r = 0; r < 16; ++r) p0[r] -= mn; for (int r = 0; r < 16; ++r) p1[r] -= mn;
   for (int r = 0; r < 16; ++r) p0[r] = __builtin_amdgcn_exp2f(p0[r]);
 }
-__device__ __forceinline__ void finishSM(f32x16& p0, f32x16& p1, float alpha, float& l_reg, bf16x8& pa0, bf16x8& pa1, bf16x8& pa2, bf16x8& pa3) {
+__device__ __forceinline__ void finishSM_s(f32x16& p0, f32x16& p1, float alpha, float& l_reg, bf16x8& pa0, bf16x8& pa1, bf16x8& pa2, bf16x8& pa3) {
   for (int r = 0; r < 16; ++r) p1[r] = __builtin_amdgcn_exp2f(p1[r]);
   float ps = 0; for (int r = 0; r < 16; ++r) ps += p0[r]; for (int r = 0; r < 16; ++r) ps += p1[r];
   { auto rr = __builtin_amdgcn_permlane32_swap(__float_as_uint(ps), __float_as_uint(ps), false, false);
@@ -271,13 +276,26 @@
   PK4(p0, 0, pa0); PK4(p0, 8, pa1); PK4(p1, 0, pa2); PK4(p1, 8, pa3);
 #undef PK4
 }
+__device__ __forceinline__ void partialSM(f32x16& p0) { for (int r = 0; r < 16; ++r) p0[r] = __builtin_amdgcn_exp2f(p0[r]); }
+__device__ __forceinline__ void finishSM(f32x16& p0, f32x16& p1, float& l_reg, bf16x8& pa0, bf16x8& pa1, bf16x8& pa2, bf16x8& pa3) {
+  for (int r = 0; r < 16; ++r) p1[r] = __builtin_amdgcn_exp2f(p1[r]);
+  float ps = 0; for (int r = 0; r < 16; ++r) ps += p0[r]; for (int r = 0; r < 16; ++r) ps += p1[r];
+  l_reg += ps;
+#define PK4(P, BASE, OUT) do { unsigned a0 = cvtpk(P[BASE + 0], P[BASE + 1]), a1 = cvtpk(P[BASE + 2], P[BASE + 3]);   \
+    unsigned b0 = cvtpk(P[BASE + 4], P[BASE + 5]), b1 = cvtpk(P[BASE + 6], P[BASE + 7]);                              \
+    auto r0 = __builtin_amdgcn_permlane32_swap(a0, b0, false, false); auto r1 = __builtin_amdgcn_permlane32_swap(a1, b1, false, false); \
+    u32x4 w = {r0[0], r1[0], r0[1], r1[1]}; OUT = *reinterpret_cast<bf16x8*>(&w); } while (0)
+  PK4(p0, 0, pa0); PK4(p0, 8, pa1); PK4(p1, 0, pa2); PK4(p1, 8, pa3);
+#undef PK4
+}
 __device__ __forceinline__ void qkt(f32x16& p0, f32x16& p1, const bf16* Ks, const bf16x8* qr, int r32, int hi) {
   p0 = f32x16{}; p1 = f32x16{};
   for (int d0 = 0; d0 < 8; ++d0) { int cb = (d0 * 16 + hi * 8) * 2;
     bf16x8 b0 = *reinterpret_cast<const bf16x8*>((const char*)Ks + KSWZ(r32, cb));
     bf16x8 b1 = *reinterpret_cast<const bf16x8*>((const char*)Ks + KSWZ(32 + r32, cb));
     p0 = __builtin_amdgcn_mfma_f32_32x32x16_bf16(b0, qr[d0], p0, 0, 0, 0);
-    p1 = __builtin_amdgcn_mfma_f32_32x32x16_bf16(b1, qr[d0], p1, 0, 0, 0); }
+    p1 = __builtin_amdgcn_mfma_f32_32x32x16_bf16(b1, qr[d0], p1, 0, 0, 0);
+    if (d0 & 1) asm volatile("" ::: "memory"); }
 }
 __device__ __forceinline__ int v_st(int k, int c) { const int kk = (k & ~0xC) | ((k & 4) << 1) | ((k & 8) >> 1); return ((kk >> 3) * 4 + (c >> 5)) * 512 + ((kk & 7) * 32 + (c & 31)) * 2; }
 __device__ __forceinline__ int v_rd_base(int lane) { return ((lane & 3) << 3) | (((lane >> 2) & 3) << 6) | (((lane >> 4) & 1) << 5) | (((lane >> 5) & 1) << 8); }
@@ -300,53 +318,102 @@
   pv_one<0>(o[0], vb, pa0, pa1, pa2, pa3); pv_one<1>(o[1], vb, pa0, pa1, pa2, pa3); pv_one<2>(o[2], vb, pa0, pa1, pa2, pa3); pv_one<3>(o[3], vb, pa0, pa1, pa2, pa3);
 }
 
-__device__ __forceinline__ void attn_dense_body(const bf16* Qb, const bf16* __restrict__ Kh, const bf16* __restrict__ Vh, bf16* Ob, int seq, char* lds) {
-  int tid_ = threadIdx.x; asm volatile("" : "+v"(tid_));
-  const int tid = tid_, wid = tid >> 6, lane = tid & 63, r32 = lane & 31, hi = lane >> 5;
-  bf16* V_lds = (bf16*)lds; bf16* K_lds = (bf16*)(lds + 2 * SHM_V);
-  float* ws = (float*)(lds + 2 * SHM_V + 2 * SHM_K) + wid * 64; float* li_l = ws; float* al_l = ws + 32;
+constexpr int ST_K = 0, ST_V = 3 * (int)SHM_K, ST_WS = ST_V + 4 * (int)SHM_V, ST_BYTES = ST_WS + NW * 64 * 4;
+#define ABAR() do { asm volatile("s_waitcnt lgkmcnt(0)" ::: "memory"); __builtin_amdgcn_s_barrier(); asm volatile("" ::: "memory"); } while (0)
+template <bool SAFE, int ABL = 0>
+__device__ __forceinline__ void attn_stag_body(const bf16* Qb, const bf16* __restrict__ Kh, const bf16* __restrict__ Vh, bf16* Ob, int seq, char* lds, int tid_) {
+  const int tid = tid_, wid = __builtin_amdgcn_readfirstlane(tid >> 6), lane = tid & 63, r32 = lane & 31, hi = lane >> 5, half = wid >> 2;
+  char* K_lds = lds + ST_K; char* V_lds = lds + ST_V;
+  float* ws = (float*)(lds + ST_WS) + wid * 64; float* li_l = ws; float* al_l = ws + 32;
   float m_reg = -1e30f, l_reg = 0; f32x16 o[4] = {}; bf16x8 qr[8];
   const bf16* Qw = Qb + (long)(wid * QBLK + r32) * LDQ + hi * 8;
 #pragma unroll
   for (int d0 = 0; d0 < 8; ++d0) qr[d0] = *reinterpret_cast<const bf16x8*>(Qw + d0 * 16);
-  const int sr = tid >> 4, sc = (tid & 15) * 8, vst0 = v_st(sr, sc), vst1 = v_st(32 + sr, sc);
+  const int wl = wid & 3, c0 = 8 * half + 2 * wl;
+  int offK0, offK1, offV0, offV1;
+  { const int r0 = 4 * c0 + (lane >> 4), r1 = r0 + 4, sl = lane & 15; offK0 = r0 * LDK + ((sl ^ (r0 & 15)) << 3); offK1 = r1 * LDK + ((sl ^ (r1 & 15)) << 3);
+    const int st0 = 2 * c0 + (lane >> 5), st1 = st0 + 2; const int kk0 = ((st0 >> 2) << 3) | ((lane >> 2) & 7), kk1 = ((st1 >> 2) << 3) | ((lane >> 2) & 7);
+    const int k0 = (kk0 & ~0xC) | ((kk0 & 4) << 1) | ((kk0 & 8) >> 1), k1 = (kk1 & ~0xC) | ((kk1 & 4) << 1) | ((kk1 & 8) >> 1);
+    offV0 = k0 * LDK + (st0 & 3) * 32 + (lane & 3) * 8; offV1 = k1 * LDK + (st1 & 3) * 32 + (lane & 3) * 8; }
   const int vb0 = (int)(uintptr_t)V_lds + v_rd_base(lane);
-  struct { bf16x8 vs0, vs1, ks0, ks1; } sr_[SDEPTH];
-#define SLOAD(i, k0) do { sr_[i].vs0 = *reinterpret_cast<const bf16x8*>(&Vh[(long)((k0) + sr) * LDK + sc]); sr_[i].vs1 = *reinterpret_cast<const bf16x8*>(&Vh[(long)((k0) + 32 + sr) * LDK + sc]); \
-    sr_[i].ks0 = *reinterpret_cast<const bf16x8*>(&Kh[(long)((k0) + sr) * LDK + sc]); sr_[i].ks1 = *reinterpret_cast<const bf16x8*>(&Kh[(long)((k0) + 32 + sr) * LDK + sc]); } while (0)
-#define SWRITE(b, i) do { *(bf16x8*)((char*)V_lds + (b) * SHM_V + vst0) = sr_[i].vs0;          \
-    *(bf16x8*)((char*)V_lds + (b) * SHM_V + vst1) = sr_[i].vs1; int kc = sc * 2;               \
-    *(bf16x8*)((char*)K_lds + (b) * SHM_K + KSWZ(sr, kc)) = sr_[i].ks0;                       \
-    *(bf16x8*)((char*)K_lds + (b) * SHM_K + KSWZ(32 + sr, kc)) = sr_[i].ks1; } while (0)
-#define SWAIT() do { asm volatile("s_waitcnt vmcnt(4)" ::: "memory"); } while (0)
-#define RESC(a) do { if (__any((a) < 1.f)) { if (hi == 0) al_l[r32] = (a); asm volatile("s_waitcnt lgkmcnt(0)" ::: "memory"); \
-    for (int d = 0; d < 4; ++d) for (int r = 0; r < 16; ++r) o[d][r] *= al_l[crow(r, hi)]; } } while (0)
-  f32x16 pA0, pA1, pB0, pB1; float mnA, mnB, alA, alB; bf16x8 pa0, pa1, pa2, pa3; const int NT = seq / KVBLK;
-  constexpr int SE = 0, SO = SDEPTH - 1;
-  SLOAD(SE, 0); asm volatile("s_waitcnt vmcnt(0)" ::: "memory"); SWRITE(0, SE); __syncthreads();
-  qkt(pA0, pA1, K_lds, qr, r32, hi); partialSM(pA0, pA1, m_reg, mnA, alA);
-  SLOAD(SO, KVBLK); if (2 < NT) SLOAD(SE, 2 * KVBLK);
-  SWAIT(); SWRITE(1, SO); __syncthreads();
-  for (int j = 1; j + 1 < NT; j += 2) {
-    SBAR(); qkt(pB0, pB1, (bf16*)((char*)K_lds + SHM_K), qr, r32, hi);
-    finishSM(pA0, pA1, alA, l_reg, pa0, pa1, pa2, pa3); SBAR();
-    SLOAD(SO, (j + SDEPTH) * KVBLK); SBAR();
-    pv_d0(o, vb0, pa0, pa1, pa2, pa3); partialSM(pB0, pB1, m_reg, mnB, alB);
-    __syncthreads(); SWAIT(); SWRITE(0, SE);
-    RESC(alB); __syncthreads();
-    SBAR(); qkt(pA0, pA1, K_lds, qr, r32, hi);
-    finishSM(pB0, pB1, alB, l_reg, pa0, pa1, pa2, pa3); SBAR();
-    if (j + 3 < NT) SLOAD(SE, (j + 1 + SDEPTH) * KVBLK); SBAR();
-    pv_d0(o, vb0 + (int)SHM_V, pa0, pa1, pa2, pa3); partialSM(pA0, pA1, m_reg, mnA, alA);
-    __syncthreads(); SWAIT(); SWRITE(1, SO);
-    RESC(alA); __syncthreads();
+  typedef __attribute__((address_space(3))) unsigned* ldsu_t;
+  const __amdgpu_buffer_rsrc_t rsK = __builtin_amdgcn_make_buffer_rsrc((void*)Kh, 0, 16384 * LDK * 2, 0x00020000), rsV = __builtin_amdgcn_make_buffer_rsrc((void*)Vh, 0, 16384 * LDK * 2, 0x00020000);
+  offK0 *= 2; offK1 *= 2; offV0 *= 2; offV1 *= 2;
+#define SDMA(t) do { const int so_ = (t) * (KVBLK * LDK * 2); \
+    char* kd_ = K_lds + ((t) % 3) * SHM_K + c0 * 1024; char* vd_ = V_lds + ((t) & 3) * SHM_V + c0 * 1024; \
+    __builtin_amdgcn_raw_ptr_buffer_load_lds(rsK, (ldsu_t)(uintptr_t)kd_, 16, offK0, so_, 0, 0); __builtin_amdgcn_raw_ptr_buffer_load_lds(rsK, (ldsu_t)(uintptr_t)(kd_ + 1024), 16, offK1, so_, 0, 0); \
+    __builtin_amdgcn_raw_ptr_buffer_load_lds(rsV, (ldsu_t)(uintptr_t)vd_, 16, offV0, so_, 0, 0); __builtin_amdgcn_raw_ptr_buffer_load_lds(rsV, (ldsu_t)(uintptr_t)(vd_ + 1024), 16, offV1, so_, 0, 0); } while (0)
+#define SDMA_WAIT() asm volatile("s_waitcnt vmcnt(0)" ::: "memory")
+  const int NT = seq / KVBLK;
+  f32x16 p0, p1; bf16x8 pa0, pa1, pa2, pa3;
+#define TR8(S, VB, D0) do { if constexpr (ABL == 3) { asm volatile("" : "=v"(S##l0), "=v"(S##h0), "=v"(S##l1), "=v"(S##h1), "=v"(S##l2), "=v"(S##h2), "=v"(S##l3), "=v"(S##h3)); break; } \
+    S##l0 = tr_read<v_rd_off(D0, 0, 0)>(VB); S##h0 = tr_read<v_rd_off(D0, 0, 1)>(VB); S##l1 = tr_read<v_rd_off(D0, 1, 0)>(VB); S##h1 = tr_read<v_rd_off(D0, 1, 1)>(VB); \
+    S##l2 = tr_read<v_rd_off(D0, 2, 0)>(VB); S##h2 = tr_read<v_rd_off(D0, 2, 1)>(VB); S##l3 = tr_read<v_rd_off(D0, 3, 0)>(VB); S##h3 = tr_read<v_rd_off(D0, 3, 1)>(VB); } while (0)
+#define PKV(L, H) (bf16x8){L[0], L[1], L[2], L[3], H[0], H[1], H[2], H[3]}
+#define MFMA4(OD, S) do { if constexpr (ABL == 2) { asm volatile("" :: "v"(S##l0), "v"(S##h0), "v"(S##l1), "v"(S##h1), "v"(S##l2), "v"(S##h2), "v"(S##l3), "v"(S##h3)); break; } \
+    OD = __builtin_amdgcn_mfma_f32_32x32x16_bf16(pa0, PKV(S##l0, S##h0), OD, 0, 0, 0); OD = __builtin_amdgcn_mfma_f32_32x32x16_bf16(pa1, PKV(S##l1, S##h1), OD, 0, 0, 0); \
+    OD = __builtin_amdgcn_mfma_f32_32x32x16_bf16(pa2, PKV(S##l2, S##h2), OD, 0, 0, 0); OD = __builtin_amdgcn_mfma_f32_32x32x16_bf16(pa3, PKV(S##l3, S##h3), OD, 0, 0, 0); } while (0)
+#define LWAIT(N) do { asm volatile("s_waitcnt lgkmcnt(" #N ")" ::: "memory"); SBAR(); } while (0)
+  const int kx = (hi << 4) ^ ((r32 & 15) << 4);
+  typedef __attribute__((address_space(3))) const bf16x8* lk_t;
+#define KRD(B0, B1, KB, D0) do { if constexpr (ABL == 3) { asm volatile("" : "=v"(B0), "=v"(B1)); break; } const int a_ = (KB) + r32 * 256 + (((D0) << 5) ^ kx); B0 = *(lk_t)(uintptr_t)a_; B1 = *(lk_t)(uintptr_t)(a_ + 8192); } while (0)
+#define QM(D, B0, B1) do { if constexpr (ABL == 2) { asm volatile("" :: "v"(B0), "v"(B1)); } else { p0 = __builtin_amdgcn_mfma_f32_32x32x16_bf16(B0, qr[D], p0, 0, 0, 0); p1 = __builtin_amdgcn_mfma_f32_32x32x16_bf16(B1, qr[D], p1, 0, 0, 0); } } while (0)
+#define QK8() do { p0 = f32x16{}; p1 = f32x16{}; \
+    KRD(k20, k21, kb, 2); SBAR(); LWAIT(4); QM(0, k00, k01); SBAR(); KRD(k00, k01, kb, 3); SBAR(); LWAIT(4); QM(1, k10, k11); SBAR(); KRD(k10, k11, kb, 4); SBAR(); LWAIT(4); QM(2, k20, k21); SBAR(); \
+    KRD(k20, k21, kb, 5); SBAR(); LWAIT(4); QM(3, k00, k01); SBAR(); KRD(k00, k01, kb, 6); SBAR(); LWAIT(4); QM(4, k10, k11); SBAR(); KRD(k10, k11, kb, 7); SBAR(); LWAIT(4); QM(5, k20, k21); SBAR(); \
+    LWAIT(2); QM(6, k00, k01); SBAR(); LWAIT(0); QM(7, k10, k11); SBAR(); } while (0)
+  SDMA(0); if (half) SDMA(1);
+  SDMA_WAIT(); ABAR();
+  if (half) SDMA(2); else SDMA(1);
+  if (half) ABAR();
+  {
+    const int kb = (int)(uintptr_t)K_lds; bf16x8 k00, k01, k10, k11, k20, k21;
+    __builtin_amdgcn_s_setprio(1);
+    KRD(k00, k01, kb, 0); KRD(k10, k11, kb, 1); SBAR();
+    QK8();
+    __builtin_amdgcn_s_setprio(0);
+    ABAR();
   }
-  SBAR(); qkt(pB0, pB1, (bf16*)((char*)K_lds + SHM_K), qr, r32, hi);
-  finishSM(pA0, pA1, alA, l_reg, pa0, pa1, pa2, pa3); SBAR();
-  pv_d0(o, vb0, pa0, pa1, pa2, pa3); partialSM(pB0, pB1, m_reg, mnB, alB);
-  __syncthreads(); RESC(alB);
-  finishSM(pB0, pB1, alB, l_reg, pa0, pa1, pa2, pa3); SBAR();
-  pv_d0(o, vb0 + (int)SHM_V, pa0, pa1, pa2, pa3);
+  for (int i = 0; i < NT; ++i) {
+    const int vb = vb0 + (i & 3) * (int)SHM_V;
+    s16x4 vAl0, vAl1, vAl2, vAl3, vAh0, vAh1, vAh2, vAh3, vBl0, vBl1, vBl2, vBl3, vBh0, vBh1, vBh2, vBh3;
+    TR8(vA, vb, 0); TR8(vB, vb, 1); SBAR();
+    if constexpr (ABL != 4) { const int tw = i + 1 + half;
+      SDMA_WAIT(); if (tw + 1 < NT) SDMA(tw + 1); }
+    SBAR();
+    if constexpr (SAFE) {
+      float pmax = p0[0]; for (int r = 1; r < 16; ++r) pmax = fmaxf(pmax, p0[r]); for (int r = 0; r < 16; ++r) pmax = fmaxf(pmax, p1[r]);
+      { auto rr = __builtin_amdgcn_permlane32_swap(__float_as_uint(pmax), __float_as_uint(pmax), false, false); pmax = fmaxf(__uint_as_float(rr[0]), __uint_as_float(rr[1])); }
+      if (!__all(pmax - m_reg <= THRL)) { const float mn = fmaxf(m_reg, pmax), alpha = __builtin_amdgcn_exp2f(m_reg - mn); m_reg = mn; l_reg *= alpha;
+        if (hi == 0) al_l[r32] = alpha; asm volatile("s_waitcnt lgkmcnt(0)" ::: "memory");
+        for (int d = 0; d < 4; ++d) for (int r = 0; r < 16; ++r) o[d][r] *= al_l[crow(r, hi)]; }
+      for (int r = 0; r < 16; ++r) p0[r] -= m_reg; for (int r = 0; r < 16; ++r) p1[r] -= m_reg;
+    }
+    if constexpr (ABL != 1) { for (int r = 0; r < 16; ++r) p0[r] = __builtin_amdgcn_exp2f(p0[r]); for (int r = 0; r < 16; ++r) p1[r] = __builtin_amdgcn_exp2f(p1[r]);
+      float s0 = p0[0] + p1[0], s1 = p0[1] + p1[1], s2 = p0[2] + p1[2], s3 = p0[3] + p1[3];
+      for (int r = 4; r < 16; r += 4) { s0 += p0[r] + p1[r]; s1 += p0[r + 1] + p1[r + 1]; s2 += p0[r + 2] + p1[r + 2]; s3 += p0[r + 3] + p1[r + 3]; }
+      l_reg += (s0 + s1) + (s2 + s3); }
+#define PK4(P, BASE, OUT) do { unsigned a0 = cvtpk(P[BASE + 0], P[BASE + 1]), a1 = cvtpk(P[BASE + 2], P[BASE + 3]);   \
+    unsigned b0 = cvtpk(P[BASE + 4], P[BASE + 5]), b1 = cvtpk(P[BASE + 6], P[BASE + 7]);                              \
+    auto r0 = __builtin_amdgcn_permlane32_swap(a0, b0, false, false); auto r1 = __builtin_amdgcn_permlane32_swap(a1, b1, false, false); \
+    u32x4 w = {r0[0], r1[0], r0[1], r1[1]}; OUT = *reinterpret_cast<bf16x8*>(&w); } while (0)
+    if constexpr (ABL != 1) { PK4(p0, 0, pa0); PK4(p0, 8, pa1); PK4(p1, 0, pa2); PK4(p1, 8, pa3); }
+    else { asm volatile("" : "=v"(pa0), "=v"(pa1), "=v"(pa2), "=v"(pa3) : "v"(p0), "v"(p1)); }
+#undef PK4
+    ABAR();
+    const int kb = (int)(uintptr_t)K_lds + ((i + 1) % 3) * (int)SHM_K; const bool more = i + 1 < NT;
+    bf16x8 k00, k01, k10, k11, k20, k21;
+    __builtin_amdgcn_s_setprio(1);
+    MFMA4(o[0], vA); SBAR(); TR8(vA, vb, 2); SBAR();
+    MFMA4(o[1], vB); SBAR(); TR8(vB, vb, 3); SBAR();
+    LWAIT(8); MFMA4(o[2], vA); SBAR(); if (more) { KRD(k00, k01, kb, 0); } SBAR();
+    if (more) { LWAIT(2); } else { LWAIT(0); }
+    MFMA4(o[3], vB); SBAR(); if (more) { KRD(k10, k11, kb, 1); SBAR(); QK8(); }
+    __builtin_amdgcn_s_setprio(0);
+    if (more) ABAR();
+  }
+  if (!half) ABAR();
+  { auto rr = __builtin_amdgcn_permlane32_swap(__float_as_uint(l_reg), __float_as_uint(l_reg), false, false); l_reg = __uint_as_float(rr[0]) + __uint_as_float(rr[1]); }
   if (hi == 0) li_l[r32] = l_reg; asm volatile("s_waitcnt lgkmcnt(0)" ::: "memory");
   float rli[16];
 #pragma unroll
@@ -356,11 +423,17 @@
   for (int r = 0; r < 16; ++r) { int orow = crow(r, hi);
     for (int d0 = 0; d0 < 4; ++d0) Ow[(long)orow * LDO + d0 * 32 + r32] = f2bf(o[d0][r] * rli[r]); }
   __syncthreads();
-#undef SLOAD
-#undef SWRITE
-#undef SWAIT
-#undef RESC
-}
+#undef SDMA
+#undef SDMA_WAIT
+#undef TR8
+#undef PKV
+#undef MFMA4
+#undef QM
+#undef QK8
+#undef LWAIT
+#undef KRD
+}
+#undef ABAR
 }
 constexpr int NWAVES = 8;
 constexpr int M = 16384, D = 1024, FF = 2816, NGU = 2 * FF, NIN = 1536, NQKV = 1536;
@@ -383,10 +456,11 @@
 constexpr size_t WS_ACT = WS_XB + 32 * MiB;
 constexpr size_t WS_AB = WS_ACT, WS_GV = WS_ACT + 32 * MiB, WS_BT = WS_ACT + 48 * MiB;
 constexpr size_t WS_QB = WS_ACT, WS_KB = WS_ACT + 32 * MiB, WS_VB = WS_ACT + 40 * MiB;
-constexpr size_t WS_END = WS_ACT + 88 * MiB;
+constexpr size_t WS_OB = WS_ACT + 88 * MiB;
+constexpr size_t WS_END = WS_OB + 32 * MiB;
 static_assert(WS_XB == 78 * MiB && WS_END <= 256 * MiB && WS_BT + 32 * MiB <= WS_END, "d_ws map");
 constexpr int CW_TMO = 0, CW_BAR = 4096;
-constexpr int RING_BYTES = 131072, LDSCTL_OFF = RING_BYTES, MISC_OFF = LDSCTL_OFF + 320, LDS_BYTES = 147456;
+constexpr int RING_BYTES = 131072, LDSCTL_OFF = RING_BYTES, MISC_OFF = LDSCTL_OFF + 320, INTAB_OFF = LDSCTL_OFF + 1024, LDS_BYTES = 147456;
 
 #define GAS __attribute__((address_space(1)))
 #define LAS __attribute__((address_space(3)))
@@ -433,9 +507,9 @@
     unsigned sum, cnt, mine, sp = 0u;
     for (;;) {
         sum = 0u; cnt = 0u; mine = 0u;
-#pragma unroll
-        for (unsigned j = 0; j < 16; ++j) { const unsigned c = xb_ld(&bar[XB_XCNT(j)]); sum += c; cnt += (c > 0u) ? 1u : 0u; mine = (j == x) ? c : mine; }
-        if (sum == G) break;
+#pragma unroll 1
+        for (unsigned j = 0; j < 16; ++j) { const unsigned c = xb_ld(&bar[XB_XCNT(j)]); sum += c; cnt += (c > 0u) ? 1u : 0u; }
+        if (sum == G) { mine = xb_ld(&bar[XB_XCNT(x)]); break; }
         __builtin_amdgcn_s_sleep(1);
         if ((++sp & 255u) == 0u) { if (xb_ld(&bar[XB_TMO])) break; if (sp > XB_SPIN_CAP) { atomicAdd(&bar[XB_TMO], 1u); break; } }
     }
@@ -477,12 +551,17 @@
     LAS unsigned char* lds; int tid, lane, wave, vcu, G;
     float* out; unsigned char* ws;
 };
+__device__ __forceinline__ const float* inp(const Frame& F, int i) {
+    const unsigned long long v = *(const LAS unsigned long long*)(F.lds + INTAB_OFF + 8 * i);
+    const unsigned lo = __builtin_amdgcn_readfirstlane((unsigned)v), hi = __builtin_amdgcn_readfirstlane((unsigned)(v >> 32));
+    return (const float*)(((unsigned long long)hi << 32) | lo);
+}
 #ifndef MK_PHASES
 #define MK_PHASES 0x3ffff
 #endif
-__device__ __forceinline__ float wave_sum(float v) {
-#pragma unroll
-    for (int o = 1; o < 64; o <<= 1) v += __shfl_xor(v, o);
+__device__ __forceinline__ float wave_sum(float v, int lane) {
+#pragma unroll
+    for (int o = 1; o < 64; o <<= 1) v += pg8::shx(v, lane, o);
     return v;
 }
 template <class Src>
@@ -500,10 +579,25 @@
 __device__ __forceinline__ void p0_plain(const float* W, int ldw, int N, const float* gain, bf16* dst, int dld, int gu_half  , LAS float* scr, int item, int lane) {
     const int nblk = N / 32, kb = item / nblk, nb = item % nblk, k0 = 64 * kb, n0 = 32 * nb;
     const int drow0 = gu_half < 0 ? n0 : 256 * (n0 >> 7) + 128 * gu_half + (n0 & 127);
-    const float* Wp = W + (size_t)k0 * ldw + n0; const float* gp = gain ? gain + k0 : nullptr;
-    p0_titem([=](int kk, int nn) { const float w = Wp[(size_t)kk * ldw + nn]; return gp ? w * gp[kk] : w; }, dst + (size_t)drow0 * dld + k0, dld, scr, lane);
-}
-__device__ __forceinline__ void p0_prologue(Frame& F, const Args& A) {
+    const int lr = lane >> 3, lc = (lane & 7) * 4;
+    const float* Wp = W + (size_t)(k0 + lr) * ldw + n0 + lc;
+    f32x4 v[8];
+#pragma unroll
+    for (int i = 0; i < 8; ++i) v[i] = *(const GAS f32x4*)(Wp + (size_t)(8 * i) * ldw);
+    if (gain) {
+#pragma unroll
+        for (int i = 0; i < 8; ++i) v[i] = v[i] * gain[k0 + 8 * i + lr]; }
+#pragma unroll
+    for (int i = 0; i < 8; ++i) { LAS float* sp = scr + (8 * i + lr) * 33 + lc; sp[0] = v[i].x; sp[1] = v[i].y; sp[2] = v[i].z; sp[3] = v[i].w; }
+    LDS_WAIT(); asm volatile("" ::: "memory");
+    bf16* d = dst + (size_t)drow0 * dld + k0; const int c = lane & 7;
+#pragma unroll
+    for (int j = 0; j < 4; ++j) { const int n = (lane >> 3) + 8 * j; const LAS float* sq = scr + (8 * c) * 33 + n;
+        v4u o; o.x = pk2(sq[0 * 33], sq[1 * 33]); o.y = pk2(sq[2 * 33], sq[3 * 33]); o.z = pk2(sq[4 * 33], sq[5 * 33]); o.w = pk2(sq[6 * 33], sq[7 * 33]);
+        *(GAS v4u*)(d + (size_t)n * dld + 8 * c) = o; }
+    LDS_WAIT(); asm volatile("" ::: "memory");
+}
+__device__ __forceinline__ void p0_prologue(Frame& F) {
     LAS float* scr = (LAS float*)(F.lds + F.wave * 16384);
     const int gw = F.vcu * NWAVES + F.wave, NGW = F.G * NWAVES, lane = F.lane;
     unsigned char* ws = F.ws;
@@ -516,50 +610,56 @@
     for (int it = gw; it < NITEMS; it += NGW) {
         int r = it;
         if (r < 4 * I_F) { const int f = r / I_F; r -= f * I_F; const int L = f >> 1, second = f & 1;
-            const float* gn = A.in[second ? 15 : 1] + L * D; const float* wg = A.in[second ? 16 : 2] + (size_t)L * D * FF; const float* wu = A.in[second ? 17 : 3] + (size_t)L * D * FF; const float* wd = A.in[second ? 18 : 4] + (size_t)L * D * FF;
+            const float* gn = inp(F, second ? 15 : 1) + L * D; const float* wg = inp(F, second ? 16 : 2) + (size_t)L * D * FF; const float* wu = inp(F, second ? 17 : 3) + (size_t)L * D * FF; const float* wd = inp(F, second ? 18 : 4) + (size_t)L * D * FF;
             bf16* wgu = (bf16*)(ws + WS_WGU) + (size_t)f * NGU * D; bf16* wdt = (bf16*)(ws + WS_WD) + (size_t)f * D * FF;
             if (r < I_G) { p0_plain(wg, FF, FF, gn, wgu, D, 0, scr, r, lane); continue; } r -= I_G;
             if (r < I_G) { p0_plain(wu, FF, FF, gn, wgu, D, 1, scr, r, lane); continue; } r -= I_G;
             p0_plain(wd, D, D, nullptr, wdt, FF, -1, scr, r, lane); continue; }
         r -= 4 * I_F;
-        if (r < I_INUV) { p0_plain(A.in[6] + 512, NIN, 1024, A.in[5], (bf16*)(ws + WS_WIN) + (size_t)512 * D, D, -1, scr, r, lane); continue; } r -= I_INUV;
-        if (r < I_OUTG) { p0_plain(A.in[10] + (size_t)512 * D, D, D, nullptr, (bf16*)(ws + WS_WOUT) + 512, D, -1, scr, r, lane); continue; } r -= I_OUTG;
+        if (r < I_INUV) { p0_plain(inp(F, 6) + 512, NIN, 1024, inp(F, 5), (bf16*)(ws + WS_WIN) + (size_t)512 * D, D, -1, scr, r, lane); continue; } r -= I_INUV;
+        if (r < I_OUTG) { p0_plain(inp(F, 10) + (size_t)512 * D, D, D, nullptr, (bf16*)(ws + WS_WOUT) + 512, D, -1, scr, r, lane); continue; } r -= I_OUTG;
         if (r < I_OUTF) {
-            const int nblk = D / 32, kb = r / nblk, nb = r % nblk, k0 = 64 * kb, n0 = 32 * nb; const float* wo = A.in[10]; const float sc = 6.9053396600248786e-4f;
+            const int nblk = D / 32, kb = r / nblk, nb = r % nblk, k0 = 64 * kb, n0 = 32 * nb; const float* wo = inp(F, 10); const float sc = 6.9053396600248786e-4f;
             p0_titem([=](int kk, int nn) { const int kp = k0 + kk, g = kp >> 7, c = kp & 127; const float* w = wo + (size_t)(g * 128) * D + n0 + nn;
                     float v; if (c == 0) v = w[0]; else if (c == 64) v = w[(size_t)64 * D]; else if (c < 64) v = w[(size_t)c * D] + w[(size_t)(128 - c) * D]; else { const int j = c - 64; v = w[(size_t)(128 - j) * D] - w[(size_t)j * D]; }
                     return v * sc; }, (bf16*)(ws + WS_WOUT) + (size_t)n0 * D + k0, D, scr, lane);
             continue; }
         r -= I_OUTF;
-        if (r < I_QKV) { p0_plain(A.in[11], NQKV, NQKV, A.in[5] + D, (bf16*)(ws + WS_WQKV), D, -1, scr, r, lane); continue; } r -= I_QKV;
-        if (r < I_O) { p0_plain(A.in[14], D, D, nullptr, (bf16*)(ws + WS_WO), D, -1, scr, r, lane); continue; } r -= I_O;
+        if (r < I_QKV) { p0_plain(inp(F, 11), NQKV, NQKV, inp(F, 5) + D, (bf16*)(ws + WS_WQKV), D, -1, scr, r, lane); continue; } r -= I_QKV;
+        if (r < I_O) { p0_plain(inp(F, 14), D, D, nullptr, (bf16*)(ws + WS_WO), D, -1, scr, r, lane); continue; } r -= I_O;
         {
             const int kb = r >> 3, g = (r >> 1) & 3, ch = r & 1, k0 = 8 * kb, c = 64 * ch + lane;
             const int f = c <= 64 ? c : c - 64, ph = c <= 64 ? 0 : 32;
-            const float* wi = A.in[6] + (size_t)k0 * NIN + g * 128; float a[8] = {0.f, 0.f, 0.f, 0.f, 0.f, 0.f, 0.f, 0.f};
+            const float* wi = inp(F, 6) + (size_t)k0 * NIN + g * 128;
+            LAS float* wt = scr;
+#pragma unroll
+            for (int i = 0; i < 4; ++i) { const f32x4 w4 = *(const GAS f32x4*)(wi + (size_t)(2 * i + (lane >> 5)) * NIN + (lane & 31) * 4); *(LAS f32x4*)(wt + (2 * i + (lane >> 5)) * 128 + (lane & 31) * 4) = w4; }
+            LDS_WAIT(); asm volatile("" ::: "memory");
+            float a[8] = {0.f, 0.f, 0.f, 0.f, 0.f, 0.f, 0.f, 0.f};
             for (int d = 0; d < 128; ++d) { const float dm = ctab[(d * f - ph) & 127];
 #pragma unroll
-                for (int j = 0; j < 8; ++j) a[j] = fmaf(wi[(size_t)j * NIN + d], dm, a[j]); }
-            const float* gn = A.in[5] + k0;
+                for (int j = 0; j < 8; ++j) a[j] = fmaf(wt[j * 128 + d], dm, a[j]); }
+            const float* gn = inp(F, 5) + k0;
             v4u o; o.x = pk2(a[0] * gn[0], a[1] * gn[1]); o.y = pk2(a[2] * gn[2], a[3] * gn[3]); o.z = pk2(a[4] * gn[4], a[5] * gn[5]); o.w = pk2(a[6] * gn[6], a[7] * gn[7]);
-            *(GAS v4u*)((bf16*)(ws + WS_WIN) + (size_t)(g * 128 + c) * D + k0) = o; }
+            *(GAS v4u*)((bf16*)(ws + WS_WIN) + (size_t)(g * 128 + c) * D + k0) = o;
+            LDS_WAIT(); asm volatile("" ::: "memory"); }
     }
     const int gt = gw * 64 + lane, NGT = NGW * 64;
-    for (int i = gt; i < 320 * 32; i += NGT) { const int p = i >> 5, j = i & 31; const float pos = (float)(p < 256 ? p : p - 256); const float inv = powf(10000.f, -(float)j / 32.f); const float ang = pos * inv;
-        float2 cs; cs.x = cosf(ang); cs.y = sinf(ang); ((float2*)(ws + TAB_ROPE))[i] = cs; }
+    for (int i = gt; i < 320 * 32; i += NGT) { const int p = i >> 5, j = i & 31; const float pos = (float)(p < 256 ? p : p - 256); const float inv = __builtin_amdgcn_exp2f(-(float)j * (13.287712379549449f / 32.f)); const float ang = pos * inv;
+        float2 cs; sincospif(ang * 0.31830988618379067f, &cs.y, &cs.x); ((float2*)(ws + TAB_ROPE))[i] = cs; }
     for (int i = gt; i < 128 * 128; i += NGT) { const int n2 = i >> 7, k1 = i & 127; float s, c; sincospif((float)(n2 * k1) / 8192.f, &s, &c); float2 cs; cs.x = c; cs.y = s; ((float2*)(ws + TAB_TW))[i] = cs; }
     for (int i = gt; i < 256 * 128; i += NGT) { const int row = i >> 7, n1 = i & 127, k1 = row >> 1; float s, c; sincospif((float)((n1 * k1) & 127) / 64.f, &s, &c);
         ((bf16*)(ws + TAB_P1))[i] = (bf16)f2bf((row & 1) ? -s : c); }
     for (int i = gt; i < 256 * 256; i += NGT) { const int row = i >> 8, kk = i & 255, k2 = row >> 1, n2 = kk & 127; float s, c; sincospif((float)((n2 * k2) & 127) / 64.f, &s, &c);
         const float v = (row & 1) ? (kk < 128 ? s : -c) : (kk < 128 ? c : s); ((bf16*)(ws + TAB_P2))[i] = (bf16)f2bf(v); }
-    for (int i = gt; i < 4 * 128 * 128; i += NGT) ((bf16*)(ws + TAB_WS))[i] = (bf16)f2bf(A.in[8][i]);
+    for (int i = gt; i < 4 * 128 * 128; i += NGT) ((bf16*)(ws + TAB_WS))[i] = (bf16)f2bf(inp(F, 8)[i]);
 }
 __device__ __forceinline__ void refresh_rows(Frame& F, const float* X, float* ss) {
     const int gw = F.vcu * NWAVES + F.wave, NGW = F.G * NWAVES;
     for (int m = gw; m < M; m += NGW) { const GAS f32x4* xr = (const GAS f32x4*)(X + (size_t)m * D) + F.lane; f32x4 v[4]; float s = 0.f;
 #pragma unroll
         for (int j = 0; j < 4; ++j) { v[j] = xr[64 * j]; s += (v[j].x * v[j].x + v[j].y * v[j].y) + (v[j].z * v[j].z + v[j].w * v[j].w); }
-        s = wave_sum(s); if (F.lane == 0) ss[m] = s;
+        s = wave_sum(s, F.lane); if (F.lane == 0) ss[m] = s;
         GAS unsigned long long* o8 = (GAS unsigned long long*)((bf16*)(F.ws + WS_XB) + (size_t)m * D) + F.lane;
 #pragma unroll
         for (int j = 0; j < 4; ++j) o8[64 * j] = (unsigned long long)pk2(v[j].x, v[j].y) | ((unsigned long long)pk2(v[j].z, v[j].w) << 32); }
@@ -570,20 +670,22 @@
 #pragma unroll
         for (int j = 0; j < 4; ++j) { const f32x4 gv = ((const GAS f32x4*)g)[64 * j + F.lane]; xr[64 * j] = xr[64 * j] * r * gv; } }
 }
-__device__ __forceinline__ void rope_rows(Frame& F, const Args& A) {
+__device__ __forceinline__ void rope_rows(Frame& F) {
     const int gw = F.vcu * NWAVES + F.wave, NGW = F.G * NWAVES, lane = F.lane;
     const float2* rt = (const float2*)(F.ws + TAB_ROPE);
     for (int it = gw; it < M * 10; it += NGW) { const int t = it / 10, h = it - t * 10;
         unsigned* p = h < 8 ? (unsigned*)((bf16*)(F.ws + WS_QB) + (size_t)t * 1024 + h * 128) + lane : (unsigned*)((bf16*)(F.ws + WS_KB) + (size_t)t * 256 + (h - 8) * 128) + lane;
-        const float* g = h < 8 ? A.in[12] : A.in[13];
+        const float* g = h < 8 ? inp(F, 12) : inp(F, 13);
         const unsigned w = *p; float x0 = bf2f(w & 0xffffu), x1 = bf2f(w >> 16);
-        const float rs = __builtin_amdgcn_rsqf(wave_sum(x0 * x0 + x1 * x1) * (1.f / 128.f) + 1e-6f);
+        const float rs = __builtin_amdgcn_rsqf(wave_sum(x0 * x0 + x1 * x1, lane) * (1.f / 128.f) + 1e-6f);
         x0 = x0 * rs * g[2 * lane]; x1 = x1 * rs * g[2 * lane + 1];
         const float2 cs = lane < 32 ? rt[(t >> 6) * 32 + lane] : rt[(256 + (t & 63)) * 32 + lane - 32];
-        *p = pk2(x0 * cs.x - x1 * cs.y, x0 * cs.y + x1 * cs.x); }
+        const float osc = h < 8 ? att::SCALE * 1.4426950408889634f : 1.f;
+        *p = pk2((x0 * cs.x - x1 * cs.y) * osc, (x0 * cs.y + x1 * cs.x) * osc); }
 }
 __device__ __forceinline__ void pv_stage(const bf16* src, size_t rstride, int nrows, char* lds, int tid) {
     const int sr = tid >> 4, sc = (tid & 15) * 8;
+#pragma unroll 4
     for (int r = sr; r < nrows; r += 32) { const bf16x8 v = *(const bf16x8*)(src + (size_t)r * rstride + sc);
         *(bf16x8*)(lds + (r >> 6) * 16384 + att::v_st(r & 63, sc)) = v; }
 }
@@ -628,7 +730,7 @@
             for (int d0 = 0; d0 < 4; ++d0) { const int c = 32 * d0 + r32; dst[d0 * 32] = (bf16)f2bf(c <= 64 ? o[d0][2 * t] : o[d0][2 * t + 1]); } }
     }
 }
-__device__ __forceinline__ void gate_phase(Frame& F, const Args& A) {
+__device__ __forceinline__ void gate_phase(Frame& F) {
     char* lds = (char*)F.lds; const int tid = F.tid, w = F.wave, lane = F.lane, r32 = lane & 31, hi = lane >> 5;
     const bf16* WS = (const bf16*)(F.ws + TAB_WS); bf16* AB = (bf16*)(F.ws + WS_AB); const bf16* GV = (const bf16*)(F.ws + WS_GV);
     const int vb = (int)(uintptr_t)lds + att::v_rd_base(lane); const int rb = w & 3, ch = w >> 2;
@@ -636,14 +738,14 @@
     for (int it = F.vcu; it < 512; it += F.G) { const int c = it >> 2, g = it & 3;
         __syncthreads();
         {
-            const float* vn = A.in[7] + g * 128 + sc; float gn[8];
+            const float* vn = inp(F, 7) + g * 128 + sc; float gn[8];
 #pragma unroll
             for (int j = 0; j < 8; ++j) gn[j] = vn[j];
 #pragma unroll
             for (int p = 0; p < 4; ++p) { const int r = sr + 32 * p; const bf16x8 v = *(const bf16x8*)(GV + (size_t)(128 * c + r) * 512 + g * 128 + sc); float x[8]; float s = 0.f;
 #pragma unroll
                 for (int j = 0; j < 8; ++j) { x[j] = bf2f((unsigned short)v[j]); s += x[j] * x[j]; }
-                s += __shfl_xor(s, 1); s += __shfl_xor(s, 2); s += __shfl_xor(s, 4); s += __shfl_xor(s, 8);
+                s += pg8::shx(s, lane, 1); s += pg8::shx(s, lane, 2); s += pg8::shx(s, lane, 4); s += pg8::shx(s, lane, 8);
                 const float rs = __builtin_amdgcn_rsqf(s * (1.f / 128.f) + 1e-6f);
                 v4u o; o.x = pk2(x[0] * rs * gn[0], x[1] * rs * gn[1]); o.y = pk2(x[2] * rs * gn[2], x[3] * rs * gn[3]); o.z = pk2(x[4] * rs * gn[4], x[5] * rs * gn[5]); o.w = pk2(x[6] * rs * gn[6], x[7] * rs * gn[7]);
                 *(v4u*)(lds + (r >> 6) * 16384 + att::v_st(r & 63, sc)) = o; } }
@@ -656,7 +758,7 @@
                        att::pv_one<0>(o[0], vb + 16384, pa[4], pa[5], pa[6], pa[7]); att::pv_one<1>(o[1], vb + 16384, pa[4], pa[5], pa[6], pa[7]); }
         else         { att::pv_one<2>(o[0], vb, pa[0], pa[1], pa[2], pa[3]); att::pv_one<3>(o[1], vb, pa[0], pa[1], pa[2], pa[3]);
                        att::pv_one<2>(o[0], vb + 16384, pa[4], pa[5], pa[6], pa[7]); att::pv_one<3>(o[1], vb + 16384, pa[4], pa[5], pa[6], pa[7]); }
-        const float* bs = A.in[9] + g * 128;
+        const float* bs = inp(F, 9) + g * 128;
 #pragma unroll
         for (int r = 0; r < 16; ++r) { const int p = 32 * rb + att::crow(r, hi); const float b = bs[p]; bf16* up = AB + (size_t)(128 * c + p) * 1024 + 512 + g * 128 + 64 * ch + r32;
 #pragma unroll
@@ -666,6 +768,8 @@
 constexpr int N_PHASES = 18;
 __device__ __forceinline__ float* rowss_ptr(unsigned char* ws, int k) { return (float*)(ws + WS_ROWSS) + (size_t)k * M; }
 
+__device__ __forceinline__ int launder_s(int v) { v = __builtin_amdgcn_readfirstlane(v); asm volatile("" : "+s"(v)); return v; }
+template <class T> __device__ __forceinline__ T* launder_p(T* p) { const unsigned long long u = (unsigned long long)p; const unsigned lo = (unsigned)launder_s((int)(unsigned)u), hi = (unsigned)launder_s((int)(unsigned)(u >> 32)); return (T*)(((unsigned long long)hi << 32) | lo); }
 __global__ void __launch_bounds__(NWAVES * 64, 2) mk_fwd(Args args) {
     extern __shared__ __attribute__((aligned(16))) unsigned char lds[];
     Frame F;
@@ -673,51 +777,75 @@
     F.tid = threadIdx.x; F.lane = F.tid & 63; F.wave = __builtin_amdgcn_readfirstlane(F.tid >> 6);
     F.G = gridDim.x; { const int bx = blockIdx.x; F.vcu = (F.G % 8 == 0) ? (bx % 8) * (F.G / 8) + bx / 8 : bx; }
     F.out = args.out; F.ws = args.ws;
-    unsigned char* ws = args.ws;
+    int bx = blockIdx.x;
     volatile LAS unsigned* MISC = (volatile LAS unsigned*)(F.lds + MISC_OFF);
     for (int u = F.tid; u < (LDS_BYTES - LDSCTL_OFF) / 4; u += NWAVES * 64) ((LAS unsigned*)(F.lds + LDSCTL_OFF))[u] = 0u;
     __syncthreads();
+    if (F.tid < 20) *(LAS unsigned long long*)(F.lds + INTAB_OFF + 8 * F.tid) = (unsigned long long)args.in[F.tid];
+    if (F.tid == 20) *(LAS unsigned long long*)(F.lds + INTAB_OFF + 8 * 20) = (unsigned long long)args.xsrc;
+    __syncthreads();
     const int lo = args.ph_lo, hi = args.ph_hi;
-    XcdBarrier bar; bar.bar = (unsigned*)(ws + WS_CTL) + CW_BAR + args.li * XCD_BAR_WORDS; bar.x = 0; bar.st = nullptr;
-    if (hi - lo > 1) bar = xcd_barrier_post((unsigned*)(ws + WS_CTL) + CW_BAR + args.li * XCD_BAR_WORDS, MISC + 8);
-
+    XcdBarrier bar; bar.bar = (unsigned*)(args.ws + WS_CTL) + CW_BAR + args.li * XCD_BAR_WORDS; bar.x = 0; bar.st = nullptr;
+    if (hi - lo > 1) bar = xcd_barrier_post((unsigned*)(args.ws + WS_CTL) + CW_BAR + args.li * XCD_BAR_WORDS, MISC + 8);
+
+#ifndef MK_REP_PH
+#define MK_REP_PH -1
+#define MK_REP_N 0
+#endif
     for (int ph = lo; ph < hi; ++ph) {
-        asm volatile("" : "+v"(F.tid), "+v"(F.lane));
+      const int reps = (ph == MK_REP_PH) ? 1 + MK_REP_N : 1;
+      for (int rep = 0; rep < reps; ++rep) {
+        const int dry = rep + 1 < reps;
+        asm volatile("v_mbcnt_lo_u32_b32 %0, -1, 0\n\tv_mbcnt_hi_u32_b32 %0, -1, %0" : "=&v"(F.lane)); F.tid = F.wave * 64 + F.lane; F.lds = (LAS unsigned char*)(uintptr_t)launder_s((int)(uintptr_t)F.lds);
+        bar.bar = launder_p(bar.bar); bar.x = (unsigned)launder_s((int)bar.x);
+        F.ws = launder_p(F.ws); F.out = launder_p(F.out); F.vcu = launder_s(F.vcu); F.G = launder_s(F.G); F.wave = launder_s(F.wave); bx = launder_s(bx);
+        unsigned char* ws = F.ws;
         if (!((MK_PHASES >> ph) & 1)) {}
-        else if (ph == 0) { p0_prologue(F, args); refresh_rows(F, args.xsrc, rowss_ptr(ws, args.ss_idx)); }
+        else if (ph == 0) { p0_prologue(F); refresh_rows(F, inp(F, 20), rowss_ptr(ws, args.ss_idx)); }
         else if (ph == 1 || ph == 7 || ph == 9 || ph == 15) {
             const int f = ph == 1 ? 0 : (ph == 7 ? 1 : (ph == 9 ? 2 : 3)); const int ssi = ph == 1 ? 0 : (ph == 7 ? 2 : (ph == 9 ? 3 : 5));
-            pg8::Gemm g{(const bf16*)(ws + WS_XB), (const bf16*)(ws + WS_WGU) + (size_t)f * NGU * D, M, NGU, D}; pg8::StaticOrder S; S.init(M, NGU, F.G, (int)blockIdx.x);
+            pg8::Gemm g{(const bf16*)(ws + WS_XB), (const bf16*)(ws + WS_WGU) + (size_t)f * NGU * D, M, NGU, D}; pg8::StaticOrder S; S.init(M, NGU, F.G, bx);
             pg8::EpiGU E{(bf16*)(ws + WS_ACT), FF, rowss_ptr(ws, ssi), 1.f / D};
-            pg8::gemm_phase<pg8::EpiGU, pg8::StaticOrder, true, true>(F.lds, g, S, E);
+            pg8::gemm_phase<pg8::EpiGU, pg8::StaticOrder, true, true>(F.lds, g, S, E, F.tid);
         }
         else if (ph == 2 || ph == 8 || ph == 10 || ph == 16 || ph == 6 || ph == 14) {
             const bool dn = !(ph == 6 || ph == 14); const int f = ph == 2 ? 0 : (ph == 8 ? 1 : (ph == 10 ? 2 : 3));
             const int sso = ph == 2 ? 1 : (ph == 6 ? 2 : (ph == 8 ? 3 : (ph == 10 ? 4 : (ph == 14 ? 5 : 6))));
-            const bf16* A = dn ? (const bf16*)(ws + WS_ACT) : (ph == 6 ? (const bf16*)(ws + WS_AB) : (const bf16*)(ws + WS_QB));
+            const bf16* A = dn ? (const bf16*)(ws + WS_ACT) : (ph == 6 ? (const bf16*)(ws + WS_AB) : (const bf16*)(ws + WS_OB));
             const bf16* Bt = dn ? (const bf16*)(ws + WS_WD) + (size_t)f * D * FF : (ph == 6 ? (const bf16*)(ws + WS_WOUT) : (const bf16*)(ws + WS_WO));
-            pg8::Gemm g{A, Bt, M, D, dn ? FF : D}; pg8::StaticOrder S; S.init(M, D, F.G, (int)blockIdx.x);
-            pg8::EpiRes E{(ph == 2 && args.ss_idx == 0) ? args.xsrc : F.out, F.out, (bf16*)(ws + WS_XB), rowss_ptr(ws, sso), dn ? 0.5f : 1.f};
-            pg8::gemm_phase<pg8::EpiRes, pg8::StaticOrder, false, true>(F.lds, g, S, E);
+            pg8::Gemm g{A, Bt, M, D, dn ? FF : D}; pg8::StaticOrder S; S.init(M, D, F.G, bx);
+            pg8::EpiRes E{(ph == 2 && args.ss_idx == 0) ? inp(F, 20) : F.out, F.out, (bf16*)(ws + WS_XB), rowss_ptr(ws, sso), dn ? 0.5f : 1.f, dry};
+            pg8::gemm_phase<pg8::EpiRes, pg8::StaticOrder, false, true>(F.lds, g, S, E, F.tid);
         }
         else if (ph == 3 || ph == 11) {
             const bool l0 = ph == 3;
-            pg8::Gemm g{(const bf16*)(ws + WS_XB), l0 ? (const bf16*)(ws + WS_WIN) : (const bf16*)(ws + WS_WQKV), M, 1536, D}; pg8::StaticOrder S; S.init(M, 1536, F.G, (int)blockIdx.x);
+            pg8::Gemm g{(const bf16*)(ws + WS_XB), l0 ? (const bf16*)(ws + WS_WIN) : (const bf16*)(ws + WS_WQKV), M, 1536, D}; pg8::StaticOrder S; S.init(M, 1536, F.G, bx);
             pg8::EpiRoute E{(bf16*)(ws + WS_ACT), l0 ? (bf16*)(ws + WS_GV) : (bf16*)(ws + WS_KB), l0 ? (size_t)256 : (size_t)(WS_VB - WS_KB) / 2, l0 ? 512 : 256, l0 ? 2 : 99, rowss_ptr(ws, l0 ? 1 : 4), 1.f / D};
-            pg8::gemm_phase<pg8::EpiRoute, pg8::StaticOrder, true, true>(F.lds, g, S, E);
+            pg8::gemm_phase<pg8::EpiRoute, pg8::StaticOrder, true, true>(F.lds, g, S, E, F.tid);
         }
-        else if (ph == 4) { fourier1_phase(F); gate_phase(F, args); }
+        else if (ph == 4) { fourier1_phase(F); if (!dry) gate_phase(F); }
         else if (ph == 5) { fourier2_phase(F); }
-        else if (ph == 12) { rope_rows(F, args); }
+        else if (ph == 12) { if (!dry) rope_rows(F); }
         else if (ph == 13) {
-            const int h = F.vcu >> 5, kvh = h >> 2; int seq = M; asm volatile("" : "+s"(seq));
+            const int h = F.vcu >> 5, kvh = h >> 2; const int seq = launder_s(M);
+            float m0l; { const float* gq = inp(F, 12); const float* gk = inp(F, 13); float mq = fmaxf(fabsf(gq[F.lane]), fabsf(gq[F.lane + 64])), mk = fmaxf(fabsf(gk[F.lane]), fabsf(gk[F.lane + 64]));
+#pragma unroll
+                for (int o = 1; o < 64; o <<= 1) { mq = fmaxf(mq, pg8::shx(mq, F.lane, o)); mk = fmaxf(mk, pg8::shx(mk, F.lane, o)); }
+                m0l = (11.313708499f * 1.4426950408889634f) * mq * mk; }
+            const bool fast = __builtin_amdgcn_readfirstlane((int)(m0l <= 64.f)) != 0;
 #pragma unroll 1
             for (int i = 0; i < 2; ++i) { const int qb = 2 * (F.vcu & 31) + i;
-                att::bf16* Q = (att::bf16*)(ws + WS_QB) + (size_t)qb * 256 * 1024 + h * 128;
-                att::attn_dense_body(Q, (const att::bf16*)(ws + WS_KB) + kvh * 128, (const att::bf16*)(ws + WS_VB) + kvh * 128, Q, seq, (char*)lds); }
+                att::bf16* Q = (att::bf16*)(ws + WS_QB) + (size_t)qb * 256 * 1024 + h * 128; att::bf16* O = (att::bf16*)(ws + WS_OB) + (size_t)qb * 256 * 1024 + h * 128;
+                const att::bf16* Kp = (const att::bf16*)(ws + WS_KB) + kvh * 128; const att::bf16* Vp = (const att::bf16*)(ws + WS_VB) + kvh * 128;
+
+#ifdef MK_ABL
+                if (dry) { att::attn_stag_body<false, MK_ABL>(Q, Kp, Vp, O, seq, (char*)lds, F.tid); continue; }
+#endif
+                if (fast) att::attn_stag_body<false>(Q, Kp, Vp, O, seq, (char*)lds, F.tid); else att::attn_stag_body<true>(Q, Kp, Vp, O, seq, (char*)lds, F.tid); }
         }
-        else if (ph == 17) { final_rows(F, rowss_ptr(ws, 6), args.in[19]); }
-        if (ph + 1 < hi) xcd_barrier(bar);
+        else if (ph == 17) { if (!dry) final_rows(F, rowss_ptr(ws, 6), inp(F, 19)); }
+        if (ph + 1 < hi || dry) xcd_barrier(bar);
+      }
     }
 }
 
```
